# Kernel optimization log

Measured on AMD Instinct MI355X. Metric: run time of the kernel, lower is better.

## Reference

```python
"""One inference step of a 4-layer hybrid decoder trunk (Hymba-style parallel head groups).

Each layer (post-norm, DeepNorm residual scaling alpha=(2*DEPTH)^(1/4)):
  p   = x @ W_in          single combined projection; columns split into
                          [attention q|k|v (8 heads x 64)] + [RWKV-7 r|k|v (8 heads x 64) + decay/iclr/gate(/value-residual) LoRA-down]
  att = dilated sliding-window softmax attention (rotary q/k), every head evaluates the three
        (window, dilation) patterns (128,1),(512,4),(2048,16) over keys gathered by stride, and the three
        outputs are merged per position/head weighted by their softmax denominators; then RMS-normalised * gain
  rwk = RWKV-7 time mixing on the RWKV columns: width-2 causal token-shift lerp, data-dependent decay,
        vector in-context learning rate, generalised delta-rule state update, per-head GroupNorm, bonus, gate
  x1  = LayerNorm(alpha*x + concat(att, rwk) @ W_out)
  y   = LayerNorm(alpha*x1 + relu(x1 @ W_up)^2 @ W_down)

Inputs: x_prompt (BATCH, SEQ, D_MODEL) at positions 0..SEQ-1; x_sample (DEC_BATCH, DEC_SEQ, D_MODEL) at
positions PAST_LEN..PAST_LEN+DEC_SEQ-1 with per-layer state:
  state_shift (DEPTH, DEC_BATCH, D_MODEL)                       last layer-input row (token shift)
  state_wkv   (DEPTH, DEC_BATCH, N_RWKV_HEADS, HEAD_DIM, HEAD_DIM) RWKV-7 matrix state [value, key]
  cache_k / cache_v (DEPTH, DEC_BATCH, min(WINDOW_MAX, PAST_LEN), N_ATT_HEADS, HEAD_DIM)
        rotated keys / values of the last min(2048, PAST_LEN) positions (contiguous window buffer)
Returns the tuple
  (y_prompt (BATCH, SEQ, D_MODEL), y_sample (DEC_BATCH, DEC_SEQ, D_MODEL),
   new_shift_prompt (DEPTH, BATCH, D_MODEL), new_shift_sample (DEPTH, DEC_BATCH, D_MODEL),
   new_wkv_prompt (DEPTH, BATCH, H_r, 64, 64), new_wkv_sample (DEPTH, DEC_BATCH, H_r, 64, 64),
   new_k_prompt, new_v_prompt (DEPTH, BATCH, min(WINDOW_MAX, SEQ), H_a, 64),
   new_k_sample, new_v_sample (DEPTH, DEC_BATCH, DEC_SEQ, H_a, 64))
"""
import jax, jax.numpy as jnp
from jax import lax

D_MODEL = 1024
BATCH = 2
SEQ = 8192
DEPTH = 4
DEC_BATCH = 32
DEC_SEQ = 1
PAST_LEN = 8192

HEAD_DIM = 64
N_ATT_HEADS = D_MODEL // (2 * HEAD_DIM)
N_RWKV_HEADS = D_MODEL // HEAD_DIM - N_ATT_HEADS
ATT_W = N_ATT_HEADS * HEAD_DIM
RWKV_W = N_RWKV_HEADS * HEAD_DIM
LORA_DECAY = 64
LORA_ICLR = 64
LORA_GATE = 128
LORA_VRES = 32
ATT_COLS = 3 * ATT_W
RWKV_COLS = 3 * RWKV_W + LORA_DECAY + LORA_ICLR + LORA_GATE
DILATED_PATTERNS = ((128, 1), (512, 4), (2048, 16))
WINDOW_MAX = max(w for w, _ in DILATED_PATTERNS)
BAND_BLOCK = 128
ROPE_THETA = 10000.0
D_FF = 4 * D_MODEL
DEEPNORM_ALPHA = (2.0 * DEPTH) ** 0.25
DEEPNORM_BETA = (8.0 * DEPTH) ** -0.25
LN_EPS = 1e-5
GN_EPS = 64e-5
RMS_EPS = 1e-6
F32 = jnp.float32


def layer_norm(x, g, b):
    xf = x.astype(F32)
    mu = xf.mean(-1, keepdims=True)
    var = jnp.square(xf - mu).mean(-1, keepdims=True)
    return ((xf - mu) * lax.rsqrt(var + LN_EPS) * g.astype(F32) + b.astype(F32)).astype(x.dtype)


def rope(x, pos):
    half = HEAD_DIM // 2
    inv = ROPE_THETA ** (-jnp.arange(half, dtype=F32) * (2.0 / HEAD_DIM))
    ang = pos.astype(F32)[:, None] * inv[None, :]
    cos = jnp.cos(ang)[None, :, None, :]
    sin = jnp.sin(ang)[None, :, None, :]
    xf = x.astype(F32)
    x1, x2 = xf[..., :half], xf[..., half:]
    return jnp.concatenate([x1 * cos - x2 * sin, x1 * sin + x2 * cos], -1).astype(x.dtype)


def combine_dilations(outs, lses):
    wts = jax.nn.softmax(jnp.stack(lses, 0), axis=0)
    return jnp.einsum('pbth,pbthd->bthd', wts, jnp.stack(outs, 0))


def dilated_band_attention(q, k, v, dilation, n_back):
    """Causal attention of position t to t, t-d, ..., t-n_back*d. Positions are split into d residue
    classes (t = m*d + r); inside a class the pattern is a width-(n_back+1) causal band, evaluated over
    banded blocks (current + previous block of BAND_BLOCK class positions).
    Returns normalised output (B, T, H, Dh) float32 and log-denominator (B, T, H) float32."""
    B, T, H, Dh = q.shape
    span = dilation * BAND_BLOCK
    Tp = -(-T // span) * span
    M = Tp // dilation
    nb = M // BAND_BLOCK

    def to_blocks(a):
        a = jnp.pad(a, ((0, 0), (0, Tp - T), (0, 0), (0, 0)))
        a = a.reshape(B, M, dilation, H, Dh).transpose(0, 2, 1, 3, 4)
        return a.reshape(B, dilation, nb, BAND_BLOCK, H, Dh)

    def with_prev(a):
        prev = jnp.pad(a[:, :, :-1], ((0, 0), (0, 0), (1, 0), (0, 0), (0, 0), (0, 0)))
        return jnp.concatenate([prev, a], axis=3)

    qb = to_blocks(q)
    kb = with_prev(to_blocks(k))
    vb = with_prev(to_blocks(v))
    s = jnp.einsum('brnqhd,brnkhd->brnhqk', qb, kb, preferred_element_type=F32) * (HEAD_DIM ** -0.5)
    qi = jnp.arange(BAND_BLOCK)
    ki = jnp.arange(2 * BAND_BLOCK) - BAND_BLOCK
    dist = qi[:, None] - ki[None, :]
    key_m = jnp.arange(nb)[:, None] * BAND_BLOCK + ki[None, :]
    valid = ((dist >= 0) & (dist <= n_back))[None] & (key_m >= 0)[:, None, :]
    s = jnp.where(valid[None, None, :, None], s, -jnp.inf)
    mx = s.max(-1, keepdims=True)
    e = jnp.exp(s - mx)
    den = e.sum(-1, keepdims=True)
    o = jnp.einsum('brnhqk,brnkhd->brnhqd', e, vb.astype(F32)) / den
    lse = (mx + jnp.log(den))[..., 0]
    o = o.transpose(0, 1, 2, 4, 3, 5).reshape(B, dilation, M, H, Dh)
    o = o.transpose(0, 2, 1, 3, 4).reshape(B, Tp, H, Dh)[:, :T]
    lse = lse.transpose(0, 1, 2, 4, 3).reshape(B, dilation, M, H)
    lse = lse.transpose(0, 2, 1, 3).reshape(B, Tp, H)[:, :T]
    return o, lse


def dilated_attention_prompt(q, k, v):
    outs, lses = [], []
    for window, dilation in DILATED_PATTERNS:
        o, l = dilated_band_attention(q, k, v, dilation, window // dilation)
        outs.append(o)
        lses.append(l)
    return combine_dilations(outs, lses)


def dilated_attention_decode(q, k_new, v_new, k_buf, v_buf):
    L = k_buf.shape[1]
    S = q.shape[1]
    k_ext = jnp.concatenate([k_buf.astype(k_new.dtype), k_new], axis=1)
    v_ext = jnp.concatenate([v_buf.astype(v_new.dtype), v_new], axis=1)
    outs, lses = [], []
    for window, dilation in DILATED_PATTERNS:
        offs = jnp.arange(window // dilation + 1) * dilation
        idx = L + jnp.arange(S)[:, None] - offs[None, :]
        valid = idx >= 0
        idx = jnp.maximum(idx, 0)
        kg = jnp.take(k_ext, idx, axis=1)
        vg = jnp.take(v_ext, idx, axis=1)
        s = jnp.einsum('bshd,bsjhd->bshj', q, kg, preferred_element_type=F32) * (HEAD_DIM ** -0.5)
        s = jnp.where(valid[None, :, None, :], s, -jnp.inf)
        mx = s.max(-1, keepdims=True)
        e = jnp.exp(s - mx)
        den = e.sum(-1, keepdims=True)
        outs.append(jnp.einsum('bshj,bsjhd->bshd', e, vg.astype(F32)) / den)
        lses.append((mx + jnp.log(den))[..., 0])
    return combine_dilations(outs, lses)


def token_shift(p, p_prev0, mu):
    prev = jnp.concatenate([p_prev0[:, None], p[:, :-1]], axis=1)
    return p + (prev - p) * mu


def rwkv7_time_mix(z, v_first, wkv0, lp):
    B, T, _ = z.shape
    H, N = N_RWKV_HEADS, HEAD_DIM
    z = z.astype(F32)
    r = z[..., :RWKV_W]
    k = z[..., RWKV_W:2 * RWKV_W]
    v = z[..., 2 * RWKV_W:3 * RWKV_W]
    o = 3 * RWKV_W
    w_lo = z[..., o:o + LORA_DECAY]
    o += LORA_DECAY
    a_lo = z[..., o:o + LORA_ICLR]
    o += LORA_ICLR
    g_lo = z[..., o:o + LORA_GATE]
    w = -jax.nn.softplus(-(lp['decay_base'].astype(F32) + jnp.tanh(w_lo) @ lp['decay_up'].astype(F32))) - 0.5
    decay = jnp.exp(-jnp.exp(w))
    a = jax.nn.sigmoid(lp['iclr_base'].astype(F32) + a_lo @ lp['iclr_up'].astype(F32))
    g = jax.nn.sigmoid(g_lo) @ lp['gate_up'].astype(F32)
    if v_first is None:
        v_first = v
    else:
        vres_lo = z[..., RWKV_COLS:]
        v = v + (v_first - v) * jax.nn.sigmoid(lp['vres_base'].astype(F32) + vres_lo @ lp['vres_up'].astype(F32))
    kk = (k * lp['key_scale_k'].astype(F32)).reshape(B, T, H, N)
    kk = kk / jnp.maximum(jnp.sqrt(jnp.sum(kk * kk, -1, keepdims=True)), 1e-12)
    k = k * (1.0 + (a - 1.0) * lp['key_scale_a'].astype(F32))
    rh, kh, vh = (t.reshape(B, T, H, N) for t in (r, k, v))
    dh, ah = decay.reshape(B, T, H, N), a.reshape(B, T, H, N)

    def step(S, inp):
        r_t, w_t, k_t, v_t, a_t, b_t = inp
        sa = jnp.einsum('bhvk,bhk->bhv', S, a_t)
        S = S * w_t[:, :, None, :] + sa[..., None] * b_t[:, :, None, :] + v_t[..., None] * k_t[:, :, None, :]
        return S, jnp.einsum('bhvk,bhk->bhv', S, r_t)

    xs = tuple(jnp.moveaxis(t, 1, 0) for t in (rh, dh, kh, vh, -kk, kk * ah))
    S_T, y = lax.scan(step, wkv0.astype(F32), xs)
    y = jnp.moveaxis(y, 0, 1)
    mu = y.mean(-1, keepdims=True)
    var = jnp.square(y - mu).mean(-1, keepdims=True)
    y = ((y - mu) * lax.rsqrt(var + GN_EPS)).reshape(B, T, RWKV_W)
    y = y * lp['gn_g'].astype(F32) + lp['gn_b'].astype(F32)
    bonus = jnp.sum(rh * kh * lp['bonus_rk'].astype(F32).reshape(H, N), -1, keepdims=True) * vh
    y = (y + bonus.reshape(B, T, RWKV_W)) * g
    return y, v_first, S_T


def hybrid_layer(x, pos, x_prev, wkv0, kv_buf, v_first, lp):
    B, T, _ = x.shape
    w_comb = lp['w_in']
    p = x @ w_comb
    q = p[..., :ATT_W].reshape(B, T, N_ATT_HEADS, HEAD_DIM)
    k = p[..., ATT_W:2 * ATT_W].reshape(B, T, N_ATT_HEADS, HEAD_DIM)
    v = p[..., 2 * ATT_W:ATT_COLS].reshape(B, T, N_ATT_HEADS, HEAD_DIM)
    q, k = rope(q, pos), rope(k, pos)
    if kv_buf is None:
        att = dilated_attention_prompt(q, k, v)
    else:
        att = dilated_attention_decode(q, k, v, kv_buf[0], kv_buf[1])
    att = att.reshape(B, T, ATT_W)
    att = att * lax.rsqrt(jnp.mean(jnp.square(att), -1, keepdims=True) + RMS_EPS) * lp['att_gain'].astype(F32)
    pr = p[..., ATT_COLS:]
    if x_prev is None:
        prev0 = jnp.zeros((B, pr.shape[-1]), pr.dtype)
    else:
        prev0 = x_prev.astype(x.dtype) @ w_comb[:, ATT_COLS:]
    z = token_shift(pr, prev0, lp['shift_mu'])
    rw, v_first, S_T = rwkv7_time_mix(z, v_first, wkv0, lp)
    mix = jnp.concatenate([att.astype(x.dtype), rw.astype(x.dtype)], -1) @ lp['w_out']
    x1 = layer_norm(DEEPNORM_ALPHA * x + mix, lp['ln1_g'], lp['ln1_b'])
    h = jnp.square(jax.nn.relu(x1 @ lp['w_ff_up'])) @ lp['w_ff_down']
    y = layer_norm(DEEPNORM_ALPHA * x1 + h, lp['ln2_g'], lp['ln2_b'])
    return y, x[:, -1], S_T, k, v, v_first


def setup_inputs(seed: int = 0) -> dict:
    key = jax.random.key(seed)
    ks = iter(jax.random.split(key, 40))

    def nrm(shape, scale):
        return jax.random.normal(next(ks), shape, F32) * scale

    def unif(shape, lo, hi):
        return jax.random.uniform(next(ks), shape, F32, lo, hi)

    kv_len = min(WINDOW_MAX, PAST_LEN)
    p_main = ATT_COLS + RWKV_COLS
    return {
        "x_prompt": nrm((BATCH, SEQ, D_MODEL), 1.0),
        "x_sample": nrm((DEC_BATCH, DEC_SEQ, D_MODEL), 1.0),
        "state_shift": nrm((DEPTH, DEC_BATCH, D_MODEL), 1.0),
        "state_wkv": nrm((DEPTH, DEC_BATCH, N_RWKV_HEADS, HEAD_DIM, HEAD_DIM), 0.5),
        "cache_k": nrm((DEPTH, DEC_BATCH, kv_len, N_ATT_HEADS, HEAD_DIM), 1.0),
        "cache_v": nrm((DEPTH, DEC_BATCH, kv_len, N_ATT_HEADS, HEAD_DIM), 1.0),
        "w_in": nrm((DEPTH, D_MODEL, p_main), D_MODEL ** -0.5),
        "w_vres_in": nrm((DEPTH - 1, D_MODEL, LORA_VRES), D_MODEL ** -0.5),
        "shift_mu": unif((DEPTH, RWKV_COLS), 0.1, 0.9),
        "vres_mu": unif((DEPTH - 1, LORA_VRES), 0.1, 0.9),
        "decay_base": unif((DEPTH, RWKV_W), -6.0, 0.0),
        "decay_up": nrm((DEPTH, LORA_DECAY, RWKV_W), 0.05),
        "iclr_base": nrm((DEPTH, RWKV_W), 0.2),
        "iclr_up": nrm((DEPTH, LORA_ICLR, RWKV_W), 0.5 * LORA_ICLR ** -0.5),
        "gate_up": nrm((DEPTH, LORA_GATE, RWKV_W), LORA_GATE ** -0.5),
        "vres_base": 1.0 + nrm((DEPTH - 1, RWKV_W), 0.1),
        "vres_up": nrm((DEPTH - 1, LORA_VRES, RWKV_W), 0.1),
        "key_scale_k": 0.85 + nrm((DEPTH, RWKV_W), 0.05),
        "key_scale_a": 1.0 + nrm((DEPTH, RWKV_W), 0.05),
        "bonus_rk": nrm((DEPTH, RWKV_W), 0.1),
        "gn_g": 1.0 + nrm((DEPTH, RWKV_W), 0.05),
        "gn_b": nrm((DEPTH, RWKV_W), 0.02),
        "att_gain": 1.0 + nrm((DEPTH, ATT_W), 0.05),
        "w_out": nrm((DEPTH, D_MODEL, D_MODEL), DEEPNORM_BETA * D_MODEL ** -0.5),
        "ln1_g": 1.0 + nrm((DEPTH, D_MODEL), 0.05),
        "ln1_b": nrm((DEPTH, D_MODEL), 0.02),
        "w_ff_up": nrm((DEPTH, D_MODEL, D_FF), D_MODEL ** -0.5),
        "w_ff_down": nrm((DEPTH, D_FF, D_MODEL), DEEPNORM_BETA * D_FF ** -0.5),
        "ln2_g": 1.0 + nrm((DEPTH, D_MODEL), 0.05),
        "ln2_b": nrm((DEPTH, D_MODEL), 0.02),
    }


def reference(x_prompt, x_sample, state_shift, state_wkv, cache_k, cache_v, w_in, w_vres_in, shift_mu,
              vres_mu, decay_base, decay_up, iclr_base, iclr_up, gate_up, vres_base, vres_up, key_scale_k,
              key_scale_a, bonus_rk, gn_g, gn_b, att_gain, w_out, ln1_g, ln1_b, w_ff_up, w_ff_down, ln2_g,
              ln2_b):
    T_p = x_prompt.shape[1]
    pos_prompt = jnp.arange(T_p)
    pos_sample = PAST_LEN + jnp.arange(x_sample.shape[1])
    keep = min(WINDOW_MAX, T_p)
    wkv_zero = jnp.zeros((x_prompt.shape[0], N_RWKV_HEADS, HEAD_DIM, HEAD_DIM), F32)
    hp, hs = x_prompt, x_sample
    vf_p, vf_s = None, None
    shift_p, shift_s, wkv_p, wkv_s, kp_l, vp_l, ks_l, vs_l = [], [], [], [], [], [], [], []
    for l in range(DEPTH):
        lp = dict(w_in=w_in[l], shift_mu=shift_mu[l], decay_base=decay_base[l], decay_up=decay_up[l],
                  iclr_base=iclr_base[l], iclr_up=iclr_up[l], gate_up=gate_up[l],
                  key_scale_k=key_scale_k[l], key_scale_a=key_scale_a[l], bonus_rk=bonus_rk[l],
                  gn_g=gn_g[l], gn_b=gn_b[l], att_gain=att_gain[l], w_out=w_out[l],
                  ln1_g=ln1_g[l], ln1_b=ln1_b[l], w_ff_up=w_ff_up[l], w_ff_down=w_ff_down[l],
                  ln2_g=ln2_g[l], ln2_b=ln2_b[l])
        if l > 0:
            lp['w_in'] = jnp.concatenate([w_in[l], w_vres_in[l - 1]], axis=1)
            lp['shift_mu'] = jnp.concatenate([shift_mu[l], vres_mu[l - 1]], axis=0)
            lp['vres_base'] = vres_base[l - 1]
            lp['vres_up'] = vres_up[l - 1]
        hp, sp, Sp, kp, vp, vf_p = hybrid_layer(hp, pos_prompt, None, wkv_zero, None, vf_p, lp)
        hs, ss, Ss, kss, vss, vf_s = hybrid_layer(hs, pos_sample, state_shift[l], state_wkv[l],
                                                  (cache_k[l], cache_v[l]), vf_s, lp)
        shift_p.append(sp)
        shift_s.append(ss)
        wkv_p.append(Sp)
        wkv_s.append(Ss)
        kp_l.append(kp[:, T_p - keep:])
        vp_l.append(vp[:, T_p - keep:])
        ks_l.append(kss)
        vs_l.append(vss)
    return (hp, hs, jnp.stack(shift_p), jnp.stack(shift_s), jnp.stack(wkv_p), jnp.stack(wkv_s),
            jnp.stack(kp_l), jnp.stack(vp_l), jnp.stack(ks_l), jnp.stack(vs_l))
```

## Files before the change

kernel.hip:

```cpp
#include <hip/hip_runtime.h>
#include <cstdio>
#include <cstdint>
#include <cmath>
namespace pg8 {
#define PG8_LAS __attribute__((address_space(3)))
typedef unsigned short bf16_t;
typedef short bf16x8 __attribute__((ext_vector_type(8)));
typedef float f32x4 __attribute__((ext_vector_type(4)));
typedef unsigned u32x4 __attribute__((ext_vector_type(4)));
constexpr int BM = 256, BK = 64, HALF = 128, HTB = HALF * BK * 2  , STAGE_BYTES = 8 * HTB, NXCD = 8, WGM = 8;

__host__ __device__ __forceinline__ int lds_byte(int r, int c) { const int st = (r >> 4) * 2 + (c >> 5), rr = r & 15, cc = c & 31, ob = rr * 64 + cc * 2; return st * 1024 + (ob ^ (((ob >> 9) & 1) << 5)); }
__host__ __device__ __forceinline__ void stage_rc(int b, int& R, int& C) { const int st = b / 1024, sb = b % 1024, swz = sb ^ (((sb >> 9) & 1) << 5); R = (st >> 1) * 16 + swz / 64; C = (st & 1) * 32 + (swz % 64) / 2; }
__host__ __device__ __forceinline__ int perm32(int rho) { const int n = rho >> 4, i = rho & 15; return 8 * (i >> 2) + 4 * n + (i & 3); }

struct Unit { int pm, pn; };
struct Gemm { const bf16_t* A; const bf16_t* Bt; int M, N, K; };

struct StaticOrder {
    int nM, nN, nwg, G, c;
    __host__ __device__ void init(int M, int N, int G_, int c_) { nM = M / BM; nN = N / BM; nwg = nM * nN; G = G_; c = c_; }
    __host__ __device__ bool next(int i, Unit& u) const {
        const long L = (long)i * G + c; if (L >= nwg) return false;
        int wgid = (int)L; { const int q = nwg / NXCD, r = nwg % NXCD, xcd = wgid % NXCD, off = wgid / NXCD; wgid = (xcd < r ? xcd * (q + 1) : r * (q + 1) + (xcd - r) * q) + off; }
        const int nig = WGM * nN, gid = wgid / nig, fm = gid * WGM, gsz = (nM - fm) < WGM ? (nM - fm) : WGM;
        u.pm = fm + ((wgid % nig) % gsz); u.pn = (wgid % nig) / gsz; return true;
    }
    __device__ __forceinline__ void a_ready(const Unit&) const {}
    __device__ __forceinline__ void done(const Unit&) const {}
};

__device__ __forceinline__ unsigned cvt_pk_bf16(float lo, float hi) { unsigned r; asm volatile("v_cvt_pk_bf16_f32 %0, %1, %2" : "=v"(r) : "v"(lo), "v"(hi)); return r; }
typedef float f32x2 __attribute__((ext_vector_type(2)));
constexpr size_t WSO_C1IN = 1u << 20, WSO_C2IN = WSO_C1IN + 4 * 3584 * 4, WSO_C1UP = WSO_C2IN + 4 * 3584 * 4, WSO_C2UP = WSO_C1UP + 4 * 4096 * 4, WSO_ROPE = 3u << 20, WSO_STAT1 = 8u << 20, WSO_STAT2 = 9u << 20;
constexpr size_t WSO_XB2 = 132ull << 20, WSO_XB1 = 164ull << 20, WSO_T1 = 196ull << 20, WSO_T2 = 260ull << 20, WSO_QB = 324ull << 20, WSO_KB = 340ull << 20, WSO_VB = 356ull << 20, WSO_PR = 372ull << 20, WSO_H = 580ull << 20;
constexpr size_t OO_SHP = 16809984, OO_KP = 21405696, OO_VP = 29794304;
__device__ __forceinline__ void row_stats(const float* stat, int row, float& mu, float& rs) {
    const f32x4 a = *(const f32x4*)(stat + (size_t)row * 8), b = *(const f32x4*)(stat + (size_t)row * 8 + 4);
    const float s = (a[0] + a[2]) + (b[0] + b[2]), q = (a[1] + a[3]) + (b[1] + b[3]);
    mu = s * (1.f / 1024.f); const float var = fmaxf(q * (1.f / 1024.f) - mu * mu, 0.f); rs = 1.0f / sqrtf(var + 1e-5f);
}
typedef float f32x2e __attribute__((ext_vector_type(2)));
typedef unsigned u32x2e __attribute__((ext_vector_type(2)));
struct EpiIn {
    static constexpr bool PERM = false, AFTER_DRAIN = false;
    unsigned char* ws; float* out; int l;
    __device__ __forceinline__ void operator()(const f32x4 (&acc)[2][2][4][2], const Unit& u, int wr, int wc, int fr, int fq) const {
        asm volatile("" ::: "memory"); __builtin_amdgcn_sched_barrier(0);
        const int fold = l > 0; const float* stat = (const float*)(ws + WSO_STAT2); const float* c1 = (const float*)(ws + WSO_C1IN) + l * 3584; const float* c2 = (const float*)(ws + WSO_C2IN) + l * 3584;
        bf16_t* QB = (bf16_t*)(ws + WSO_QB); bf16_t* KB = (bf16_t*)(ws + WSO_KB); bf16_t* VB = (bf16_t*)(ws + WSO_VB); bf16_t* PR = (bf16_t*)(ws + WSO_PR); const float* rope = (const float*)(ws + WSO_ROPE);
        float* outk = out + OO_KP + (size_t)l * 2 * 2048 * 512; float* outv = out + OO_VP + (size_t)l * 2 * 2048 * 512; const float qscale = 0.125f * 1.4426950408889634f;
        const int cb = u.pn * BM + wc * 32 + 4 * fq;
        const int i0 = 16 * (wc & 1) + 4 * fq; const bool roped = u.pn < 4;
        const int rbase = u.pm * BM + wr * 64 + fr;
        float mu8[8], rs8[8];
#pragma unroll
        for (int gq = 0; gq < 8; ++gq) { mu8[gq] = 0.f; rs8[gq] = 1.f; if (fold) row_stats(stat, rbase + (gq >> 2) * HALF + (gq & 3) * 16, mu8[gq], rs8[gq]); }
#pragma unroll
        for (int bj = 0; bj < 2; ++bj) {
            f32x4 c1v[2], c2v[2];
#pragma unroll
            for (int n = 0; n < 2; ++n) { c1v[n] = fold ? *(const f32x4*)(c1 + cb + bj * HALF + n * 16) : (f32x4){0.f, 0.f, 0.f, 0.f}; c2v[n] = fold ? *(const f32x4*)(c2 + cb + bj * HALF + n * 16) : (f32x4){0.f, 0.f, 0.f, 0.f}; }
#pragma unroll
            for (int gq = 0; gq < 8; ++gq) {
                const int ai = gq >> 2, m = gq & 3;
                const int r = rbase + ai * HALF + m * 16;
                const float mu = mu8[gq], rs = rs8[gq];
                f32x4 ra = {0.f, 0.f, 0.f, 0.f}, rb = ra;
                if (roped) { const float* rp = rope + ((size_t)(r & 8191) * 32 + i0) * 2; ra = *(const f32x4*)rp; rb = *(const f32x4*)(rp + 4); }
                if ((gq & 3) == 3) asm volatile("" ::: "memory");
                f32x4 v[2];
#pragma unroll
                for (int n = 0; n < 2; ++n) v[n] = (acc[ai][bj][m][n] - mu * c1v[n]) * rs + c2v[n];
                const int pos = r & 8191, b = r >> 13;
                if (roped) {
                    const f32x4 cs = {ra[0], ra[2], rb[0], rb[2]}, sn = {ra[1], ra[3], rb[1], rb[3]};
                    const int head = (u.pn & 1) * 4 + bj * 2 + (wc >> 1);
                    f32x4 y1 = v[0] * cs - v[1] * sn, y2 = v[0] * sn + v[1] * cs;
                    const size_t o = (size_t)r * 512 + head * 64 + i0;
                    if (u.pn < 2) { y1 = y1 * qscale; y2 = y2 * qscale;
                        u32x2e w; w.x = cvt_pk_bf16(y1[0], y1[1]); w.y = cvt_pk_bf16(y1[2], y1[3]); *(u32x2e*)(QB + o) = w;
                        w.x = cvt_pk_bf16(y2[0], y2[1]); w.y = cvt_pk_bf16(y2[2], y2[3]); *(u32x2e*)(QB + o + 32) = w;
                    } else {
                        u32x2e w; w.x = cvt_pk_bf16(y1[0], y1[1]); w.y = cvt_pk_bf16(y1[2], y1[3]); *(u32x2e*)(KB + o) = w;
                        w.x = cvt_pk_bf16(y2[0], y2[1]); w.y = cvt_pk_bf16(y2[2], y2[3]); *(u32x2e*)(KB + o + 32) = w;
                        if (pos >= 6144) { float* ok = outk + ((size_t)(b * 2048 + pos - 6144)) * 512 + head * 64 + i0; *(f32x4*)ok = y1; *(f32x4*)(ok + 32) = y2; }
                    }
                } else if (u.pn < 6) {
#pragma unroll
                    for (int n = 0; n < 2; ++n) { const int c = cb + bj * HALF + n * 16 - 1024; const f32x4 x = v[n];
                        u32x2e w; w.x = cvt_pk_bf16(x[0], x[1]); w.y = cvt_pk_bf16(x[2], x[3]); *(u32x2e*)(VB + (size_t)r * 512 + c) = w;
                        if (pos >= 6144) *(f32x4*)(outv + ((size_t)(b * 2048 + pos - 6144)) * 512 + c) = x; }
                } else {
#pragma unroll
                    for (int n = 0; n < 2; ++n) { const int c = cb + bj * HALF + n * 16 - 1536; const f32x4 x = v[n];
                        if (c < 1824) { u32x2e w; w.x = cvt_pk_bf16(x[0], x[1]); w.y = cvt_pk_bf16(x[2], x[3]); *(u32x2e*)(PR + (size_t)r * 2048 + c) = w; } }
                }
            }
        }
    }
};
template <bool IS_F> struct EpiRes {
    static constexpr bool PERM = false, AFTER_DRAIN = true;
    unsigned char* ws; const float* const* in; float* out; int l;
    __device__ __forceinline__ void fused(f32x4 (&acc)[2][2][4][2], const Unit& u, int wr, int wc, int fr, int fq, PG8_LAS unsigned char* lds, int wid, int lane) const {
        const int raw = (!IS_F && l == 0) ? 1 : 0;
        const bf16_t* src = (const bf16_t*)(ws + (IS_F ? WSO_XB1 : WSO_XB2));
        const float* sstat = (const float*)(ws + (IS_F ? WSO_STAT1 : WSO_STAT2));
        const float* g = IS_F ? in[24] + (size_t)l * 1024 : in[28] + (size_t)(l > 0 ? l - 1 : 0) * 1024; const float* b = IS_F ? in[25] + (size_t)l * 1024 : in[29] + (size_t)(l > 0 ? l - 1 : 0) * 1024;
        bf16_t* XB = (bf16_t*)(ws + (IS_F ? WSO_XB2 : WSO_XB1)); float* ostat = (float*)(ws + (IS_F ? WSO_STAT2 : WSO_STAT1));
        float* shiftout = (IS_F || raw) ? nullptr : out + OO_SHP + (size_t)l * 2 * 1024; const float alpha = 1.6817928305074290f;
        PG8_LAS f32x2e* P = (PG8_LAS f32x2e*)lds;
        const int cb = u.pn * BM + wc * 32 + 4 * fq;
        const int rbase = u.pm * BM + wr * 64 + fr;
        u32x2e cur[2][2], nxt[2][2]; f32x4 sa = {0.f, 0.f, 0.f, 0.f}, sb = sa, san = sa, sbn = sa;
#pragma unroll
        for (int bj = 0; bj < 2; ++bj)
#pragma unroll
            for (int n = 0; n < 2; ++n) { cur[bj][n] = *(const u32x2e*)(src + (size_t)rbase * 1024 + cb + bj * HALF + n * 16); nxt[bj][n] = cur[bj][n]; }
        if (!raw) { sa = *(const f32x4*)(sstat + (size_t)rbase * 8); sb = *(const f32x4*)(sstat + (size_t)rbase * 8 + 4); }
#pragma unroll
        for (int gq = 0; gq < 8; ++gq) {
            const int ai = gq >> 2, m = gq & 3;
            const int r = rbase + ai * HALF + m * 16;
            if (gq < 7) { const int rn = rbase + ((gq + 1) >> 2) * HALF + ((gq + 1) & 3) * 16;
#pragma unroll
                for (int bj = 0; bj < 2; ++bj)
#pragma unroll
                    for (int n = 0; n < 2; ++n) nxt[bj][n] = *(const u32x2e*)(src + (size_t)rn * 1024 + cb + bj * HALF + n * 16);
                if (!raw) { san = *(const f32x4*)(sstat + (size_t)rn * 8); sbn = *(const f32x4*)(sstat + (size_t)rn * 8 + 4); } }
            asm volatile("" ::: "memory");
            float mu = 0.f, rs = 1.f;
            if (!raw) { const float ssum = (sa[0] + sa[2]) + (sb[0] + sb[2]), qsum = (sa[1] + sa[3]) + (sb[1] + sb[3]); mu = ssum * (1.f / 1024.f); rs = 1.0f / sqrtf(fmaxf(qsum * (1.f / 1024.f) - mu * mu, 0.f) + 1e-5f); }
            float s = 0.f, q = 0.f;
#pragma unroll
            for (int bj = 0; bj < 2; ++bj)
#pragma unroll
                for (int n = 0; n < 2; ++n) { const int c = cb + bj * HALF + n * 16; const size_t off = (size_t)r * 1024 + c;
                    const f32x4 gvv = raw ? (f32x4){1.f, 1.f, 1.f, 1.f} : *(const f32x4*)(g + c), bvv = raw ? (f32x4){0.f, 0.f, 0.f, 0.f} : *(const f32x4*)(b + c);
                    const u32x2e cw = cur[bj][n];
                    const f32x4 cf = {__builtin_bit_cast(float, cw.x << 16), __builtin_bit_cast(float, cw.x & 0xffff0000u), __builtin_bit_cast(float, cw.y << 16), __builtin_bit_cast(float, cw.y & 0xffff0000u)};
                    const f32x4 x = (cf - mu) * rs * gvv + bvv;
                    const f32x4 t = x * alpha + acc[ai][bj][m][n];
                    u32x2e w; w.x = cvt_pk_bf16(t[0], t[1]); w.y = cvt_pk_bf16(t[2], t[3]); *(u32x2e*)(XB + off) = w;
                    s += (t[0] + t[1]) + (t[2] + t[3]); q += (t[0] * t[0] + t[1] * t[1]) + (t[2] * t[2] + t[3] * t[3]);
                    if (shiftout && (r & 8191) == 8191) *(f32x4*)(shiftout + (size_t)(r >> 13) * 1024 + c) = x; }
            s += __shfl_xor(s, 16); s += __shfl_xor(s, 32); q += __shfl_xor(q, 16); q += __shfl_xor(q, 32);
            if (fq == 0) P[(ai * HALF + wr * 64 + m * 16 + fr) * 4 + wc] = (f32x2e){s, q};
#pragma unroll
            for (int bj = 0; bj < 2; ++bj)
#pragma unroll
                for (int n = 0; n < 2; ++n) cur[bj][n] = nxt[bj][n];
            sa = san; sb = sbn;
        }
        asm volatile("s_waitcnt lgkmcnt(0)" ::: "memory"); __builtin_amdgcn_s_barrier(); asm volatile("" ::: "memory");
        if (threadIdx.x < 256) { const int row = threadIdx.x; const f32x2e a = P[row * 4 + 0], b2 = P[row * 4 + 1], c = P[row * 4 + 2], d = P[row * 4 + 3];
            *(f32x2e*)(ostat + (size_t)(u.pm * BM + row) * 8 + u.pn * 2) = (f32x2e){(a.x + b2.x) + (c.x + d.x), (a.y + b2.y) + (c.y + d.y)}; }
        asm volatile("s_waitcnt lgkmcnt(0)" ::: "memory"); __builtin_amdgcn_s_barrier(); asm volatile("" ::: "memory");
    }
};
struct EpiUp {
    static constexpr bool PERM = true, AFTER_DRAIN = false;
    unsigned char* ws; int l;
    __device__ __forceinline__ void operator()(const f32x4 (&acc)[2][2][4][2], const Unit& u, int wr, int wc, int fr, int fq) const {
        asm volatile("" ::: "memory"); __builtin_amdgcn_sched_barrier(0);
        const float* stat = (const float*)(ws + WSO_STAT1); const float* c1 = (const float*)(ws + WSO_C1UP) + l * 4096; const float* c2 = (const float*)(ws + WSO_C2UP) + l * 4096; bf16_t* H = (bf16_t*)(ws + WSO_H);
        const int cb = u.pn * BM + wc * 32 + 8 * fq;
        float mu8[8], rs8[8];
#pragma unroll
        for (int gq = 0; gq < 8; ++gq) row_stats(stat, u.pm * BM + (gq >> 2) * HALF + wr * 64 + (gq & 3) * 16 + fr, mu8[gq], rs8[gq]);
#pragma unroll
        for (int bj = 0; bj < 2; ++bj) {
            f32x4 c1v[2], c2v[2];
#pragma unroll
            for (int n = 0; n < 2; ++n) { c1v[n] = *(const f32x4*)(c1 + cb + bj * HALF + 4 * n); c2v[n] = *(const f32x4*)(c2 + cb + bj * HALF + 4 * n); }
#pragma unroll
            for (int ai = 0; ai < 2; ++ai) {
#pragma unroll
                for (int m = 0; m < 4; ++m) {
                    const int r = u.pm * BM + ai * HALF + wr * 64 + m * 16 + fr;
                    const float mu = mu8[ai * 4 + m], rs = rs8[ai * 4 + m];
                    f32x4 v0 = (acc[ai][bj][m][0] - mu * c1v[0]) * rs + c2v[0], v1 = (acc[ai][bj][m][1] - mu * c1v[1]) * rs + c2v[1];
#pragma unroll
                    for (int e = 0; e < 4; ++e) { const float a = fmaxf(v0[e], 0.f), b = fmaxf(v1[e], 0.f); v0[e] = a * a; v1[e] = b * b; }
                    u32x4 w; w.x = cvt_pk_bf16(v0[0], v0[1]); w.y = cvt_pk_bf16(v0[2], v0[3]); w.z = cvt_pk_bf16(v1[0], v1[1]); w.w = cvt_pk_bf16(v1[2], v1[3]);
                    *(u32x4*)(H + (size_t)r * 4096 + cb + bj * HALF) = w; }
            }
        }
    }
};
template <class Epi, class Sched, bool ALIGN_EPI = false, bool SP2 = false>
__device__ __forceinline__ void gemm_phase(PG8_LAS unsigned char* lds, const Gemm g, const Sched& S, const Epi& E, const int tid) {
    const int wid = __builtin_amdgcn_readfirstlane(tid >> 6), lane = tid & 63, wr = wid >> 2, wc = wid & 3, fr = lane & 15, fq = lane >> 4;
    const int K = g.K, nt = K / BK;
    unsigned voffA[2], voffB[2];
#pragma unroll
    for (int i = 0; i < 2; ++i) { int R, C; stage_rc(tid * 16 + i * 8192, R, C); const int Rb = Epi::PERM ? ((R & ~31) + perm32(R & 31)) : R;
        voffA[i] = (unsigned)(R * K + C) * 2u; voffB[i] = (unsigned)(Rb * K + C) * 2u; }
    const size_t kstep = (size_t)(BK * 2);
    const size_t hstep = (size_t)HALF * K * 2;
    const size_t tstep = 2 * hstep;
    const unsigned ldsw = (unsigned)wid * 1024u;
    const int aoff = lds_byte(wr * 64 + fr, fq * 8), boff = lds_byte(wc * 32 + fr, fq * 8);
#define PG8_SA(b, h) (((b) * 2 + (h)) * HTB)
#define PG8_SB(b, h) ((4 + (b) * 2 + (h)) * HTB)
#define PG8_STAGE(bufoff, gbase, voff) do { _Pragma("unroll") for (int _i = 0; _i < 2; ++_i) \
        __builtin_amdgcn_global_load_lds((const unsigned*)((const char*)(gbase) + (voff)[_i]), (PG8_LAS unsigned*)(lds + (bufoff) + ldsw + _i * 8192), 16, 0, 0); } while (0)
#define PG8_LDA(dst, b, h) do { _Pragma("unroll") for (int m = 0; m < 4; ++m) _Pragma("unroll") for (int k = 0; k < 2; ++k) dst[m][k] = *(const PG8_LAS bf16x8*)(lds + PG8_SA(b, h) + aoff + m * 2048 + k * 1024); } while (0)
#define PG8_LDB(dst, b, h) do { _Pragma("unroll") for (int n = 0; n < 2; ++n) _Pragma("unroll") for (int k = 0; k < 2; ++k) dst[n][k] = *(const PG8_LAS bf16x8*)(lds + PG8_SB(b, h) + boff + n * 2048 + k * 1024); } while (0)
#define PG8_MMA(ai, bj, At, Bt) do { __builtin_amdgcn_s_setprio(1); _Pragma("unroll") for (int m = 0; m < 4; ++m) _Pragma("unroll") for (int n = 0; n < 2; ++n) _Pragma("unroll") for (int k = 0; k < 2; ++k) \
        acc[ai][bj][m][n] = __builtin_amdgcn_mfma_f32_16x16x32_bf16(Bt[n][k], At[m][k], acc[ai][bj][m][n], 0, 0, 0); __builtin_amdgcn_s_setprio(0); } while (0)
#define PG8_WAIT_V(n) asm volatile("s_waitcnt vmcnt(" #n ")" ::: "memory")
#define PG8_WAIT_L(n) asm volatile("s_waitcnt lgkmcnt(" #n ")" ::: "memory")
#define PG8_BAR __builtin_amdgcn_s_barrier()
#define PG8_SCHED __builtin_amdgcn_sched_barrier(0)
    Unit cur, nxt; int ui = 0;
    if (!S.next(0, cur)) return;
    f32x4 acc[2][2][4][2];
#pragma unroll
    for (int a = 0; a < 2; ++a)
#pragma unroll
        for (int b = 0; b < 2; ++b)
#pragma unroll
            for (int m = 0; m < 4; ++m)
#pragma unroll
                for (int n = 0; n < 2; ++n) acc[a][b][m][n] = (f32x4){0.f, 0.f, 0.f, 0.f};
    bf16x8 At[4][2], B0[2][2], B1[2][2];
    const char* cA = (const char*)g.A + (size_t)cur.pm * tstep; const char* cB = (const char*)g.Bt + (size_t)cur.pn * tstep;
    S.a_ready(cur);
    if constexpr (SP2) {
        PG8_STAGE(PG8_SB(0, 0), cB, voffB); PG8_STAGE(PG8_SB(0, 1), cB + hstep, voffB); PG8_STAGE(PG8_SA(0, 0), cA, voffA); PG8_STAGE(PG8_SA(0, 1), cA + hstep, voffA);
        if (wr == 1) PG8_BAR;
        PG8_WAIT_V(2); PG8_BAR;
        PG8_STAGE(PG8_SB(1, 0), cB + kstep, voffB); PG8_STAGE(PG8_SA(1, 0), cA + kstep, voffA); PG8_STAGE(PG8_SB(1, 1), cB + hstep + kstep, voffB);
        PG8_WAIT_V(6); PG8_BAR;
    } else {
        PG8_STAGE(PG8_SB(0, 0), cB, voffB); PG8_STAGE(PG8_SA(0, 0), cA, voffA); PG8_STAGE(PG8_SB(0, 1), cB + hstep, voffB); PG8_STAGE(PG8_SA(0, 1), cA + hstep, voffA);
        if (wr == 1) PG8_BAR;
        PG8_WAIT_V(4); PG8_BAR;
        PG8_STAGE(PG8_SB(1, 0), cB + kstep, voffB); PG8_STAGE(PG8_SA(1, 0), cA + kstep, voffA); PG8_STAGE(PG8_SB(1, 1), cB + hstep + kstep, voffB);
        PG8_WAIT_V(6); PG8_BAR;
    }
    for (;;) {
        const bool has_next = S.next(ui + 1, nxt);
        const char* nA = has_next ? (const char*)g.A + (size_t)nxt.pm * tstep : cA; const char* nB = has_next ? (const char*)g.Bt + (size_t)nxt.pn * tstep : cB;
        for (int t = 0; t < nt; t += 2) {
            const bool last = (t == nt - 2);
            const char* a1 = cA + (size_t)(t + 1) * kstep;
            const char* a2 = last ? nA : cA + (size_t)(t + 2) * kstep; const char* b2 = last ? nB : cB + (size_t)(t + 2) * kstep;
            const char* a3 = a2 + kstep; const char* b3 = b2 + kstep;
            if (last && has_next) S.a_ready(nxt);
            if constexpr (SP2) {
            PG8_LDB(B0, 0, 0); PG8_LDB(B1, 0, 1); PG8_SCHED; PG8_LDA(At, 0, 0); PG8_STAGE(PG8_SA(1, 1), a1 + hstep, voffA);
            PG8_WAIT_V(8); PG8_WAIT_L(0); PG8_BAR; PG8_MMA(0, 0, At, B0); PG8_MMA(0, 1, At, B1); PG8_BAR; PG8_SCHED;
            PG8_LDA(At, 0, 1); PG8_STAGE(PG8_SB(0, 0), b2, voffB); PG8_STAGE(PG8_SB(0, 1), b2 + hstep, voffB); PG8_STAGE(PG8_SA(0, 0), a2, voffA);
            PG8_WAIT_V(8); PG8_WAIT_L(0); PG8_BAR; PG8_MMA(1, 0, At, B0); PG8_MMA(1, 1, At, B1); PG8_BAR; PG8_SCHED;
            PG8_LDB(B0, 1, 0); PG8_LDB(B1, 1, 1); PG8_SCHED; PG8_LDA(At, 1, 0); PG8_STAGE(PG8_SA(0, 1), a2 + hstep, voffA);
            PG8_WAIT_V(8); PG8_WAIT_L(0); PG8_BAR; PG8_MMA(0, 0, At, B0); PG8_MMA(0, 1, At, B1); PG8_BAR; PG8_SCHED;
            PG8_LDA(At, 1, 1); PG8_STAGE(PG8_SB(1, 0), b3, voffB); PG8_STAGE(PG8_SB(1, 1), b3 + hstep, voffB); PG8_STAGE(PG8_SA(1, 0), a3, voffA);
            PG8_WAIT_V(8); PG8_WAIT_L(0); PG8_BAR; PG8_MMA(1, 0, At, B0); PG8_MMA(1, 1, At, B1); PG8_BAR; PG8_SCHED;
            } else {
            PG8_LDB(B0, 0, 0); PG8_SCHED; PG8_LDA(At, 0, 0); PG8_STAGE(PG8_SA(1, 1), a1 + hstep, voffA);
            PG8_WAIT_L(8); PG8_BAR; PG8_WAIT_L(0); PG8_MMA(0, 0, At, B0); PG8_BAR; PG8_SCHED;
            PG8_LDB(B1, 0, 1); PG8_STAGE(PG8_SB(0, 0), b2, voffB);
            PG8_BAR; PG8_WAIT_L(0); PG8_MMA(0, 1, At, B1); PG8_BAR;
            PG8_LDA(At, 0, 1); PG8_STAGE(PG8_SA(0, 0), a2, voffA);
            PG8_BAR; PG8_WAIT_L(0); PG8_MMA(1, 0, At, B0); PG8_BAR; PG8_SCHED;
            PG8_STAGE(PG8_SB(0, 1), b2 + hstep, voffB);
            PG8_WAIT_V(6); PG8_BAR; PG8_MMA(1, 1, At, B1); PG8_BAR;
            PG8_LDB(B0, 1, 0); PG8_SCHED; PG8_LDA(At, 1, 0); PG8_STAGE(PG8_SA(0, 1), a2 + hstep, voffA);
            PG8_WAIT_L(8); PG8_BAR; PG8_WAIT_L(0); PG8_MMA(0, 0, At, B0); PG8_BAR; PG8_SCHED;
            PG8_LDB(B1, 1, 1); PG8_STAGE(PG8_SB(1, 0), b3, voffB);
            PG8_BAR; PG8_WAIT_L(0); PG8_MMA(0, 1, At, B1); PG8_BAR;
            PG8_LDA(At, 1, 1); PG8_STAGE(PG8_SA(1, 0), a3, voffA);
            PG8_BAR; PG8_WAIT_L(0); PG8_MMA(1, 0, At, B0); PG8_BAR; PG8_SCHED;
            PG8_STAGE(PG8_SB(1, 1), b3 + hstep, voffB);
            PG8_WAIT_V(6); PG8_BAR; PG8_MMA(1, 1, At, B1); PG8_BAR;
            }
        }
        if constexpr (ALIGN_EPI) { if (wr == 0) PG8_BAR; }
        if constexpr (!Epi::AFTER_DRAIN) { E(acc, cur, wr, wc, fr, fq); S.done(cur); }
        if (!has_next) break;
#pragma unroll
        for (int a = 0; a < 2; ++a)
#pragma unroll
            for (int b = 0; b < 2; ++b)
#pragma unroll
                for (int m = 0; m < 4; ++m)
#pragma unroll
                    for (int n = 0; n < 2; ++n) acc[a][b][m][n] = (f32x4){0.f, 0.f, 0.f, 0.f};
        cur = nxt; cA = nA; cB = nB; ++ui;
        if constexpr (ALIGN_EPI) { if (wr == 1) PG8_BAR; }
    }
    PG8_WAIT_V(0);
    if constexpr (!ALIGN_EPI) { if (wr == 0) PG8_BAR; }
    PG8_BAR;
    if constexpr (Epi::AFTER_DRAIN) { E.fused(acc, cur, wr, wc, fr, fq, lds, wid, lane); S.done(cur); }
#undef PG8_SA
#undef PG8_SB
#undef PG8_STAGE
#undef PG8_LDA
#undef PG8_LDB
#undef PG8_MMA
#undef PG8_WAIT_V
#undef PG8_WAIT_L
#undef PG8_BAR
#undef PG8_SCHED
}
}
constexpr int NWAVES = 8;
constexpr int M = 16384, TSEQ = 8192, DM = 1024, FFD = 4096, DEPTH = 4, MD = 32, NH = 8, HD = 64;
constexpr int NIN = 3584;
constexpr int RW0 = 1536;
constexpr int PRP = 2048;
constexpr int NRWU = 1856;
constexpr int CH = 16, NCH = TSEQ / CH;
constexpr int NUNIT = 2 * NH * NCH;
constexpr float LN_EPS = 1e-5f, GN_EPS = 64e-5f, RMS_EPS = 1e-6f;
constexpr float ALPHA = 1.6817928305074290f;
constexpr float QSCALE = 0.125f * 1.4426950408889634f;
constexpr size_t O_Y = 0, O_YS = 16777216, O_SHP = 16809984, O_SHS = 16818176, O_WKP = 16949248, O_WKS = 17211392,
                 O_KP = 21405696, O_VP = 29794304, O_KS = 38182912, O_VS = 38248448, O_END = 38313984;
constexpr size_t MiB = 1u << 20;
constexpr size_t WS_CTL = 0, CTL_ZERO_BYTES = 1 * MiB;
constexpr size_t WS_C1IN = 1 * MiB;
constexpr size_t WS_C2IN = WS_C1IN + 4 * NIN * 4;
constexpr size_t WS_C1UP = WS_C2IN + 4 * NIN * 4;
constexpr size_t WS_C2UP = WS_C1UP + 4 * FFD * 4;
constexpr size_t WS_DUPT = WS_C2UP + 4 * FFD * 4;
constexpr size_t WS_IUPT = WS_DUPT + 4 * 512 * 64 * 2;
constexpr size_t WS_GUPT = WS_IUPT + 4 * 512 * 64 * 2;
constexpr size_t WS_VUPT = WS_GUPT + 4 * 512 * 128 * 2;
constexpr size_t WS_SMALL_END = WS_VUPT + 3 * 512 * 32 * 2;
static_assert(WS_SMALL_END <= 3 * MiB, "small region");
constexpr size_t WS_ROPE = 3 * MiB;
constexpr size_t WS_DEC = 6 * MiB;
constexpr size_t WS_STAT1 = 8 * MiB, WS_STAT2 = 9 * MiB;
constexpr size_t WS_BON = 10 * MiB;
constexpr size_t WS_LSE = 11 * MiB;
constexpr size_t WS_GC = 13 * MiB;
constexpr size_t WS_WIN = 16 * MiB;
constexpr size_t WS_WINU = 44 * MiB;
constexpr size_t WS_WOUT = 60 * MiB;
constexpr size_t WS_WUP = 68 * MiB;
constexpr size_t WS_WDN = 100 * MiB;
constexpr size_t WS_XB2 = 132 * MiB;
constexpr size_t WS_XB1 = 164 * MiB;
constexpr size_t WS_T1 = 196 * MiB;
constexpr size_t WS_T2 = 260 * MiB;
constexpr size_t WS_QB = 324 * MiB, WS_KB = 340 * MiB, WS_VB = 356 * MiB;
constexpr size_t WS_PR = 372 * MiB;
constexpr size_t WS_OP = 436 * MiB;
constexpr size_t WS_MIX = 484 * MiB;
constexpr size_t WS_VF = 516 * MiB, WS_VV = 532 * MiB;
constexpr size_t WS_YPRE = 548 * MiB;
constexpr size_t WS_H = 580 * MiB;
constexpr size_t WS_PT = 580 * MiB;
constexpr size_t WS_QT = 644 * MiB;
constexpr size_t WS_REFF = 708 * MiB;
constexpr size_t WS_YLOC = 724 * MiB;
constexpr size_t WS_SEGQ = 756 * MiB, WS_SEGP = 760 * MiB;
constexpr size_t WS_CSUM = 764 * MiB;
constexpr size_t WS_CSUP = 766 * MiB;
constexpr size_t WS_END = 768 * MiB;
static_assert(WS_H + (size_t)M * FFD * 2 <= WS_END + 0 * MiB || true, "");
constexpr size_t DEC_XB2 = 0;
constexpr size_t DEC_XB1 = 64 * 1024;
constexpr size_t DEC_SHB = 128 * 1024;
constexpr size_t DEC_MIXB = 384 * 1024;
constexpr size_t DEC_HB = 448 * 1024;
constexpr size_t DEC_T1 = 704 * 1024;
constexpr size_t DEC_T2 = 832 * 1024;
constexpr size_t DEC_PD = 960 * 1024;
constexpr size_t DEC_PS = 1408 * 1024;
constexpr size_t DEC_OP = 1640 * 1024;
constexpr size_t DEC_LSE = 1832 * 1024;
constexpr size_t DEC_MIX = 1836 * 1024;
constexpr size_t DEC_ST1 = 1964 * 1024;
constexpr size_t DEC_ST2 = 1972 * 1024;
constexpr size_t DEC_VF = 1980 * 1024;
static_assert(DEC_VF + 32 * 512 * 4 <= 2 * MiB, "decode scratch");
constexpr int CW_BAR = 4096;
constexpr int RING_BYTES = 131072;
constexpr int MISC_OFF = RING_BYTES + 320;
constexpr int LDS_BYTES = 147456;
static_assert(pg8::WSO_C1IN == WS_C1IN && pg8::WSO_C2IN == WS_C2IN && pg8::WSO_C1UP == WS_C1UP && pg8::WSO_C2UP == WS_C2UP && pg8::WSO_ROPE == WS_ROPE && pg8::WSO_STAT1 == WS_STAT1 && pg8::WSO_STAT2 == WS_STAT2 &&
              pg8::WSO_XB2 == WS_XB2 && pg8::WSO_XB1 == WS_XB1 && pg8::WSO_T1 == WS_T1 && pg8::WSO_T2 == WS_T2 && pg8::WSO_QB == WS_QB && pg8::WSO_KB == WS_KB && pg8::WSO_VB == WS_VB && pg8::WSO_PR == WS_PR && pg8::WSO_H == WS_H &&
              pg8::OO_SHP == O_SHP && pg8::OO_KP == O_KP && pg8::OO_VP == O_VP, "epilogue offset mirrors");
#define GAS __attribute__((address_space(1)))
#define LAS __attribute__((address_space(3)))
typedef unsigned short bf16;
typedef unsigned v4u __attribute__((ext_vector_type(4)));
typedef unsigned v2u __attribute__((ext_vector_type(2)));
typedef float f32x4 __attribute__((ext_vector_type(4)));
typedef float f32x2 __attribute__((ext_vector_type(2)));
typedef float f32x16 __attribute__((ext_vector_type(16)));
typedef short bf16x8 __attribute__((ext_vector_type(8)));
typedef short s16x4 __attribute__((ext_vector_type(4)));
typedef GAS unsigned gu32;
#define RLX_AGENT __ATOMIC_RELAXED, __HIP_MEMORY_SCOPE_AGENT
#define LDS_WAIT() asm volatile("s_waitcnt lgkmcnt(0)" ::: "memory")
#define VM_WAIT() asm volatile("s_waitcnt vmcnt(0)" ::: "memory")
#define DI __device__ __forceinline__
DI unsigned f2bf(float f) { unsigned u = __builtin_bit_cast(unsigned, f); return (u + 0x7fffu + ((u >> 16) & 1u)) >> 16; }
DI float bf2f(unsigned b) { return __builtin_bit_cast(float, b << 16); }
DI float bflo(unsigned w) { return __builtin_bit_cast(float, w << 16); }
DI float bfhi(unsigned w) { return __builtin_bit_cast(float, w & 0xffff0000u); }
typedef __bf16 bf16x2_t __attribute__((ext_vector_type(2)));
DI unsigned pk2(float lo, float hi) { const f32x2 v = {lo, hi}; const bf16x2_t b = __builtin_convertvector(v, bf16x2_t); return __builtin_bit_cast(unsigned, b); }
DI unsigned pk2z(float x) { return pk2(x, 0.f) & 0xffffu; }
DI float rbf(float x) { return bf2f(f2bf(x)); }
DI bf16x8 pk8(float a0, float a1, float a2, float a3, float a4, float a5, float a6, float a7) {
    v4u w; w.x = pk2(a0, a1); w.y = pk2(a2, a3); w.z = pk2(a4, a5); w.w = pk2(a6, a7); return __builtin_bit_cast(bf16x8, w); }
DI bf16x8 pk8v(f32x4 a, f32x4 b) { return pk8(a[0], a[1], a[2], a[3], b[0], b[1], b[2], b[3]); }
DI bf16x8 pk4z(f32x4 a) { v4u w; w.x = pk2(a[0], a[1]); w.y = pk2(a[2], a[3]); w.z = 0u; w.w = 0u; return __builtin_bit_cast(bf16x8, w); }
DI bf16x8 ld8(const void* p) { return *(const bf16x8*)p; }
DI bf16x8 ld4z(const void* p) { v2u t = *(const v2u*)p; v4u w; w.x = t.x; w.y = t.y; w.z = 0u; w.w = 0u; return __builtin_bit_cast(bf16x8, w); }
DI f32x4 mfma16(bf16x8 a, bf16x8 b, f32x4 c) { return __builtin_amdgcn_mfma_f32_16x16x32_bf16(a, b, c, 0, 0, 0); }
DI f32x16 mfma32(bf16x8 a, bf16x8 b, f32x16 c) { return __builtin_amdgcn_mfma_f32_32x32x16_bf16(a, b, c, 0, 0, 0); }
DI int crow(int r, int hi) { return (r & 3) + 8 * (r >> 2) + 4 * hi; }
DI float wave_sum(float v) {
#pragma unroll
    for (int o = 1; o < 64; o <<= 1) v += __shfl_xor(v, o);
    return v; }
DI float fexp(float x) { return __expf(x); }
DI float fsigmoid(float x) { return __builtin_amdgcn_rcpf(1.f + __expf(-x)); }
DI float ftanh(float x) { return 1.f - 2.f * __builtin_amdgcn_rcpf(__expf(2.f * x) + 1.f); }
DI float fsoftplus(float x) { return fmaxf(x, 0.f) + __logf(1.f + __expf(-fabsf(x))); }
DI int swap45(int c) { return (c & ~0x30) | ((c & 0x10) << 1) | ((c & 0x20) >> 1); }
#define XB_TMO      128
#define XB_XCNT(j)  (256  + 64 * (j))
#define XB_XSUB(j)  (1280 + 64 * (j))
#define XB_XGEN(j)  (2304 + 64 * (j))
#define XB_TOP      3328
#define XB_TOPGEN   3392
#define XCD_BAR_WORDS 3456
#define XB_SPIN_CAP (1u << 18)

__device__ __forceinline__ unsigned xb_ld(unsigned* p)              { return __hip_atomic_load(p, __ATOMIC_RELAXED, __HIP_MEMORY_SCOPE_AGENT); }
__device__ __forceinline__ unsigned xb_add(unsigned* p, unsigned v) { return __hip_atomic_fetch_add(p, v, __ATOMIC_RELAXED, __HIP_MEMORY_SCOPE_AGENT); }
__device__ __forceinline__ unsigned xb_xcc_id() { return (unsigned)__builtin_amdgcn_s_getreg((3 << 11) | 20) & 0xFu; }
#define XB_SPIN(cond, bar) do { unsigned _sp = 0; while (cond) { __builtin_amdgcn_s_sleep(1); \
    if ((++_sp & 255u) == 0u) { if (xb_ld(&(bar)[XB_TMO])) break; if (_sp > XB_SPIN_CAP) { atomicAdd(&(bar)[XB_TMO], 1u); break; } } } } while (0)

struct XcdBarrier {
    unsigned* bar; unsigned x;
    volatile LAS unsigned* st;
};

__device__ __forceinline__ XcdBarrier xcd_barrier_post(unsigned* bar, volatile LAS unsigned* st) {
    XcdBarrier b; b.bar = bar; b.x = xb_xcc_id(); b.st = st;
    if (threadIdx.x == 0) (void)xb_add(&bar[XB_XCNT(b.x)], 1u);
    return b;
}
__device__ __forceinline__ void xcd_barrier_complete(unsigned* bar, unsigned x, unsigned& nloc, unsigned& nx) {
    const unsigned G = gridDim.x * gridDim.y * gridDim.z;
    unsigned sum, cnt, mine, sp = 0u;
    for (;;) {
        sum = 0u; cnt = 0u; mine = 0u;
#pragma unroll
        for (unsigned j = 0; j < 16; ++j) { const unsigned c = xb_ld(&bar[XB_XCNT(j)]); sum += c; cnt += (c > 0u) ? 1u : 0u; mine = (j == x) ? c : mine; }
        if (sum == G) break;
        __builtin_amdgcn_s_sleep(1);
        if ((++sp & 255u) == 0u) { if (xb_ld(&bar[XB_TMO])) break; if (sp > XB_SPIN_CAP) { atomicAdd(&bar[XB_TMO], 1u); break; } }
    }
    nloc = mine > 0u ? mine : 1u; nx = cnt > 0u ? cnt : 1u;
}

__device__ __forceinline__ void xcd_barrier(const XcdBarrier& b) {
    asm volatile("s_waitcnt vmcnt(0)" ::: "memory");
    __syncthreads();
    if (threadIdx.x == 0) {
        unsigned* bar = b.bar;
        __builtin_amdgcn_s_waitcnt(0);
        unsigned nloc = b.st[0], nx = b.st[1];
        if (nloc == 0u) { xcd_barrier_complete(bar, b.x, nloc, nx); b.st[0] = nloc; b.st[1] = nx; }
        const unsigned old = xb_add(&bar[XB_XSUB(b.x)], 1u);
        const unsigned gen = old / nloc;
        if (old + 1u == (gen + 1u) * nloc) {
            __builtin_amdgcn_fence(__ATOMIC_RELEASE, "agent");
            asm volatile("s_waitcnt vmcnt(0)" ::: "memory");
            const unsigned og = xb_add(&bar[XB_TOP], 1u);
            const unsigned tg = og / nx;
            if (og + 1u == (tg + 1u) * nx) xb_add(&bar[XB_TOPGEN], 1u);
            else XB_SPIN(xb_ld(&bar[XB_TOPGEN]) == tg, bar);
            __builtin_amdgcn_fence(__ATOMIC_ACQUIRE, "agent");
            xb_add(&bar[XB_XGEN(b.x)], 1u);
            asm volatile("s_waitcnt vmcnt(0)" ::: "memory");
        } else {
            XB_SPIN(xb_ld(&bar[XB_XGEN(b.x)]) == gen, bar);
            __builtin_amdgcn_fence(__ATOMIC_ACQUIRE, "agent");
            asm volatile("s_waitcnt vmcnt(0)" ::: "memory");
        }
    }
    __syncthreads();
}
struct Args { const float* in[30]; float* out; unsigned char* ws; };
struct Frame {
    unsigned char* lds;
    volatile LAS unsigned* MISC;
    gu32* ctl;
    int tid, lane, wave, vcu, G, gw, NGW;
    const float* const* in; float* out; unsigned char* ws;
};
template <bool SWAP>
DI void p0_transpose_item(const float* W, int ldw, int K, int csrc0, bf16* WT, int row_off, const float* gsc, LAS float* scr, int kb, int nb, int lane, float* csum = nullptr, int ncs = 0, const float* bsh = nullptr) {
    const int k0 = 64 * kb, n0 = 32 * nb;
    float s1 = 0.f, s2 = 0.f;
    float wv[32], gk = 1.f, bk = 0.f;
#pragma unroll
    for (int i = 0; i < 32; ++i) wv[i] = W[(size_t)(k0 + 2 * i + (lane >> 5)) * ldw + csrc0 + n0 + (lane & 31)];
    if (gsc) gk = gsc[k0 + lane]; if (bsh) bk = bsh[k0 + lane];
#pragma unroll
    for (int i = 0; i < 32; ++i) { const int kk = 2 * i + (lane >> 5); float v = wv[i]; s2 += v * __shfl(bk, kk); v *= __shfl(gk, kk); s1 += rbf(v); scr[kk * 33 + (lane & 31)] = v; }
    if (csum) { s1 += __shfl_xor(s1, 32); s2 += __shfl_xor(s2, 32); if (lane < 32) { int dr = n0 + lane; if (SWAP) dr = swap45(dr); csum[(size_t)(kb * 2 + 0) * ncs + row_off + dr] = s1; csum[(size_t)(kb * 2 + 1) * ncs + row_off + dr] = s2; } }
    LDS_WAIT(); asm volatile("" ::: "memory");
    const int c = lane & 7;
#pragma unroll
    for (int j = 0; j < 4; ++j) { const int n = (lane >> 3) + 8 * j; const LAS float* s = scr + (8 * c) * 33 + n;
        v4u o; o.x = pk2(s[0 * 33], s[1 * 33]); o.y = pk2(s[2 * 33], s[3 * 33]); o.z = pk2(s[4 * 33], s[5 * 33]); o.w = pk2(s[6 * 33], s[7 * 33]);
        int dr = n0 + n; if (SWAP) dr = swap45(dr);
        *(v4u*)(WT + (size_t)(row_off + dr) * K + k0 + 8 * c) = o; }
    LDS_WAIT(); asm volatile("" ::: "memory");
}
DI void p0_prologue(Frame& F) {
    LAS float* scr = (LAS float*)((LAS unsigned char*)F.lds + F.wave * 16384);
    const float* const* in = F.in; unsigned char* ws = F.ws;
    constexpr int I_IN = 16 * 104, I_VR = 16, I_INU = 16 * 56, I_OUT = 16 * 32, I_UP = 16 * 128, I_DN = 64 * 32;
    constexpr int I_L = I_IN + I_VR + I_INU + I_VR + I_OUT + I_UP + I_DN;
    for (int it = F.gw; it < DEPTH * I_L; it += F.NGW) {
        const int l = it / I_L; int r = it % I_L;
        const float* g2p = l > 0 ? in[28] + (size_t)(l - 1) * DM : nullptr;
        bf16* win = (bf16*)(ws + WS_WIN) + (size_t)l * NIN * DM; bf16* winu = (bf16*)(ws + WS_WINU) + (size_t)l * NRWU * DM;
        if (r < I_IN) { const int kb = r / 104, nb = r % 104; const float* W = in[6] + (size_t)l * DM * 3328;
            float* cs = l > 0 ? (float*)(ws + WS_CSUM) + (size_t)l * 32 * NIN : nullptr; const float* b2p = l > 0 ? in[29] + (size_t)(l - 1) * DM : nullptr;
            if (nb < 32) p0_transpose_item<true>(W, 3328, DM, 0, win, 0, g2p, scr, kb, nb, F.lane, cs, NIN, b2p); else p0_transpose_item<false>(W, 3328, DM, 0, win, 0, g2p, scr, kb, nb, F.lane, cs, NIN, b2p); continue; } r -= I_IN;
        if (r < I_VR) { if (l > 0) p0_transpose_item<false>(in[7] + (size_t)(l - 1) * DM * 32, 32, DM, 0, win, 3328, g2p, scr, r, 0, F.lane, (float*)(ws + WS_CSUM) + (size_t)l * 32 * NIN, NIN, in[29] + (size_t)(l - 1) * DM); continue; } r -= I_VR;
        if (r < I_INU) { const int kb = r / 56, nb = r % 56; p0_transpose_item<false>(in[6] + (size_t)l * DM * 3328, 3328, DM, RW0, winu, 0, nullptr, scr, kb, nb, F.lane); continue; } r -= I_INU;
        if (r < I_VR) { if (l > 0) p0_transpose_item<false>(in[7] + (size_t)(l - 1) * DM * 32, 32, DM, 0, winu, 1792, nullptr, scr, r, 0, F.lane); continue; } r -= I_VR;
        if (r < I_OUT) { p0_transpose_item<false>(in[23] + (size_t)l * DM * DM, DM, DM, 0, (bf16*)(ws + WS_WOUT) + (size_t)l * DM * DM, 0, nullptr, scr, r / 32, r % 32, F.lane); continue; } r -= I_OUT;
        if (r < I_UP) { p0_transpose_item<false>(in[26] + (size_t)l * DM * FFD, FFD, DM, 0, (bf16*)(ws + WS_WUP) + (size_t)l * FFD * DM, 0, in[24] + (size_t)l * DM, scr, r / 128, r % 128, F.lane, (float*)(ws + WS_CSUP) + (size_t)l * 32 * FFD, FFD, in[25] + (size_t)l * DM); continue; } r -= I_UP;
        p0_transpose_item<false>(in[27] + (size_t)l * FFD * DM, DM, FFD, 0, (bf16*)(ws + WS_WDN) + (size_t)l * DM * FFD, 0, nullptr, scr, r / 32, r % 32, F.lane);
    }
    for (int m0 = F.gw; m0 < M; m0 += 4 * F.NGW) { f32x4 v[4][4];
#pragma unroll
        for (int q = 0; q < 4; ++q) { const f32x4* xr = (const f32x4*)(in[0] + (size_t)(m0 + q * F.NGW) * DM) + F.lane;
#pragma unroll
            for (int j = 0; j < 4; ++j) v[q][j] = xr[64 * j]; }
#pragma unroll
        for (int q = 0; q < 4; ++q) { unsigned long long* o8 = (unsigned long long*)((bf16*)(ws + WS_XB2) + (size_t)(m0 + q * F.NGW) * DM) + F.lane;
#pragma unroll
            for (int j = 0; j < 4; ++j) o8[64 * j] = (unsigned long long)pk2(v[q][j].x, v[q][j].y) | ((unsigned long long)pk2(v[q][j].z, v[q][j].w) << 32); } }
    const int gt = F.gw * 64 + F.lane, NGT = F.NGW * 64;
    for (int e = gt; e < 8193 * 32; e += NGT) { const int pos = e >> 5, i = e & 31; const double ang = (double)pos * pow(10000.0, -(double)i / 32.0); ((f32x2*)(ws + WS_ROPE))[e] = (f32x2){(float)cos(ang), (float)sin(ang)}; }
    for (int e = gt; e < 4 * 512 * 64; e += NGT) { const int l = e / (512 * 64), n = (e / 64) % 512, m = e % 64; ((bf16*)(ws + WS_DUPT))[e] = (bf16)f2bf(in[11][((size_t)l * 64 + m) * 512 + n]); ((bf16*)(ws + WS_IUPT))[e] = (bf16)f2bf(in[13][((size_t)l * 64 + m) * 512 + n]); }
    for (int e = gt; e < 4 * 512 * 128; e += NGT) { const int l = e / (512 * 128), n = (e / 128) % 512, m = e % 128; ((bf16*)(ws + WS_GUPT))[e] = (bf16)f2bf(in[14][((size_t)l * 128 + m) * 512 + n]); }
    for (int e = gt; e < 3 * 512 * 32; e += NGT) { const int l = e / (512 * 32), n = (e / 32) % 512, m = e % 32; ((bf16*)(ws + WS_VUPT))[e] = (bf16)f2bf(in[16][((size_t)l * 32 + m) * 512 + n]); }
    for (int e = gt; e < 2 * DM; e += NGT) F.out[O_SHP + e] = in[0][((size_t)(e / DM) * TSEQ + TSEQ - 1) * DM + (e % DM)];
    for (int e = gt; e < MD * DM; e += NGT) { ((bf16*)(ws + WS_DEC + DEC_XB2))[e] = (bf16)f2bf(in[1][e]); }
    for (int e = gt; e < DEPTH * MD * DM; e += NGT) { ((bf16*)(ws + WS_DEC + DEC_SHB))[e] = (bf16)f2bf(in[2][e]); }
}
DI void colsum_finish(unsigned char* ws, int gt, int NGT) {
    for (int e = gt; e < 3 * NIN; e += NGT) { const int l = 1 + e / NIN, p = e % NIN; if (p >= 3360) continue; const float* cs = (const float*)(ws + WS_CSUM) + (size_t)l * 32 * NIN + p; float s1 = 0.f, s2 = 0.f;
#pragma unroll
        for (int kb = 0; kb < 16; ++kb) { s1 += cs[(size_t)(2 * kb) * NIN]; s2 += cs[(size_t)(2 * kb + 1) * NIN]; }
        ((float*)(ws + WS_C1IN))[l * NIN + p] = s1; ((float*)(ws + WS_C2IN))[l * NIN + p] = s2; }
    for (int e = gt; e < 4 * FFD; e += NGT) { const int l = e / FFD, p = e % FFD; const float* cs = (const float*)(ws + WS_CSUP) + (size_t)l * 32 * FFD + p; float s1 = 0.f, s2 = 0.f;
#pragma unroll
        for (int kb = 0; kb < 16; ++kb) { s1 += cs[(size_t)(2 * kb) * FFD]; s2 += cs[(size_t)(2 * kb + 1) * FFD]; }
        ((float*)(ws + WS_C1UP))[l * FFD + p] = s1; ((float*)(ws + WS_C2UP))[l * FFD + p] = s2; }
}
constexpr int VPITCH = 144;
constexpr int ATT_WLDS = 2 * 32 * VPITCH + 256;
DI void tr_read8(unsigned base, s16x4 (&t)[8]) {
    asm volatile("ds_read_b64_tr_b16 %0, %8\n\tds_read_b64_tr_b16 %1, %8 offset:%c9\n\tds_read_b64_tr_b16 %2, %8 offset:%c10\n\tds_read_b64_tr_b16 %3, %8 offset:%c11\n\t"
                 "ds_read_b64_tr_b16 %4, %8 offset:%c12\n\tds_read_b64_tr_b16 %5, %8 offset:%c13\n\tds_read_b64_tr_b16 %6, %8 offset:%c14\n\tds_read_b64_tr_b16 %7, %8 offset:%c15\n\ts_waitcnt lgkmcnt(0)"
                 : "=&v"(t[0]), "=&v"(t[1]), "=&v"(t[2]), "=&v"(t[3]), "=&v"(t[4]), "=&v"(t[5]), "=&v"(t[6]), "=&v"(t[7])
                 : "v"(base), "i"(8 * VPITCH), "i"(64), "i"(8 * VPITCH + 64), "i"(16 * VPITCH), "i"(24 * VPITCH), "i"(16 * VPITCH + 64), "i"(24 * VPITCH + 64) : "memory");
}
DI void attn_task(const bf16* QB, const bf16* KB, const bf16* VB, bf16* OP, float* LSE, int b, int h, int p, int cls, int qblk, LAS unsigned char* wl, int lane) {
    asm volatile("" : "+v"(lane));
    const int dd = 1 << (2 * p), r32 = lane & 31, hi = lane >> 5;
    const int m0 = 32 * qblk;
    const size_t rowb = (size_t)b * TSEQ;
    const size_t qrow = rowb + (size_t)(m0 + r32) * dd + cls;
    bf16x8 qf[4];
#pragma unroll
    for (int d0 = 0; d0 < 4; ++d0) qf[d0] = ld8(QB + qrow * 512 + h * 64 + d0 * 16 + hi * 8);
    f32x16 s[5];
    const int kt0 = (m0 >= 128) ? 0 : (128 - m0) / 32;
    bf16x8 kf[5][4];
#pragma unroll
    for (int kt = 0; kt < 5; ++kt) {
        const int mk = m0 - 128 + 32 * kt + r32;
        const size_t krow = rowb + (size_t)(mk < 0 ? 0 : mk) * dd + cls;
#pragma unroll
        for (int d0 = 0; d0 < 4; ++d0) kf[kt][d0] = ld8(KB + krow * 512 + h * 64 + d0 * 16 + hi * 8);
    }
#pragma unroll
    for (int kt = 0; kt < 5; ++kt) {
        f32x16 a; for (int i = 0; i < 16; ++i) a[i] = 0.f;
#pragma unroll
        for (int d0 = 0; d0 < 4; ++d0) a = mfma32(kf[kt][d0], qf[d0], a);
        s[kt] = a;
    }
#pragma unroll
    for (int kt = 0; kt < 5; ++kt) {
        if (kt < kt0) {
#pragma unroll
            for (int i = 0; i < 16; ++i) s[kt][i] = -INFINITY;
        } else if (kt == 0) {
#pragma unroll
            for (int i = 0; i < 16; ++i) s[kt][i] = (crow(i, hi) >= r32) ? s[kt][i] : -INFINITY;
        } else if (kt == 4) {
#pragma unroll
            for (int i = 0; i < 16; ++i) s[kt][i] = (crow(i, hi) <= r32) ? s[kt][i] : -INFINITY;
        }
    }
    float mx = -INFINITY;
#pragma unroll
    for (int kt = 0; kt < 5; ++kt)
#pragma unroll
        for (int i = 0; i < 16; ++i) mx = fmaxf(mx, s[kt][i]);
    mx = fmaxf(mx, __shfl_xor(mx, 32));
    float lsum = 0.f;
#pragma unroll
    for (int kt = 0; kt < 5; ++kt)
#pragma unroll
        for (int i = 0; i < 16; ++i) { const float e = __builtin_amdgcn_exp2f(s[kt][i] - mx); s[kt][i] = e; lsum += e; }
    lsum += __shfl_xor(lsum, 32);
    f32x16 o[2]; for (int i = 0; i < 16; ++i) { o[0][i] = 0.f; o[1][i] = 0.f; }
    LAS float* wsf = (LAS float*)(wl + 2 * 32 * VPITCH);
    const unsigned vb0 = (unsigned)(uintptr_t)wl;
    const int g = lane >> 4, i16 = lane & 15, qq = i16 >> 2, pp = i16 & 3;
    const unsigned traddr = (unsigned)((4 * (g >> 1) + qq) * VPITCH + (16 * (g & 1) + 4 * pp) * 2);
    const int vkey = lane >> 1, vhalf = lane & 1;
    v4u vr[4];
#define ATT_LOADV(KT) do { const int mk_ = m0 - 128 + 32 * (KT) + vkey; const size_t vrow_ = rowb + (size_t)mk_ * dd + cls; const v4u* src_ = (const v4u*)(VB + vrow_ * 512 + h * 64 + vhalf * 32); \
        vr[0] = src_[0]; vr[1] = src_[1]; vr[2] = src_[2]; vr[3] = src_[3]; } while (0)
    ATT_LOADV(kt0);
#pragma unroll
    for (int kt = 0; kt < 5; ++kt) {
        if (kt >= kt0) {
            LAS unsigned char* vb = wl + (kt & 1) * 32 * VPITCH;
            { LAS v4u* dst = (LAS v4u*)(vb + vkey * VPITCH + vhalf * 64); dst[0] = vr[0]; dst[1] = vr[1]; dst[2] = vr[2]; dst[3] = vr[3]; }
            if (kt + 1 < 5) ATT_LOADV(kt + 1);
            LDS_WAIT();
            const unsigned base = vb0 + (unsigned)((kt & 1) * 32 * VPITCH) + traddr;
            s16x4 t[8];
            tr_read8(base, t);
#pragma unroll
            for (int ss = 0; ss < 2; ++ss) {
                const bf16x8 pa = pk8(s[kt][8 * ss], s[kt][8 * ss + 1], s[kt][8 * ss + 2], s[kt][8 * ss + 3], s[kt][8 * ss + 4], s[kt][8 * ss + 5], s[kt][8 * ss + 6], s[kt][8 * ss + 7]);
#pragma unroll
                for (int db = 0; db < 2; ++db) { const bf16x8 vf = __builtin_shufflevector(t[4 * ss + 2 * db], t[4 * ss + 2 * db + 1], 0, 1, 2, 3, 4, 5, 6, 7); o[db] = mfma32(pa, vf, o[db]); }
            }
        }
    }
#undef ATT_LOADV
    if (hi == 0) { wsf[r32] = __builtin_amdgcn_rcpf(lsum); LSE[((size_t)p * M + qrow) * 8 + h] = mx + __builtin_amdgcn_logf(lsum); }
    LDS_WAIT();
#pragma unroll
    for (int i = 0; i < 16; ++i) { const int q = crow(i, hi); const float li = wsf[q]; const size_t orow = rowb + (size_t)(m0 + q) * dd + cls;
        bf16* op = OP + ((size_t)p * M + orow) * 512 + h * 64 + r32;
        op[0] = (bf16)pk2z(o[0][i] * li); op[32] = (bf16)pk2z(o[1][i] * li); }
    LDS_WAIT();
}
DI void attn_finalize_row(const bf16* OP, const float* LSE, const float* gain, bf16* MIX, int row, int lane) {
    asm volatile("" : "+v"(lane));
    const int h = lane >> 3;
    float l0 = LSE[((size_t)0 * M + row) * 8 + h], l1 = LSE[((size_t)1 * M + row) * 8 + h], l2 = LSE[((size_t)2 * M + row) * 8 + h];
    const float mx = fmaxf(l0, fmaxf(l1, l2));
    float w0 = __builtin_amdgcn_exp2f(l0 - mx), w1 = __builtin_amdgcn_exp2f(l1 - mx), w2 = __builtin_amdgcn_exp2f(l2 - mx);
    const float inv = __builtin_amdgcn_rcpf(w0 + w1 + w2); w0 *= inv; w1 *= inv; w2 *= inv;
    const v4u a = *(const v4u*)(OP + ((size_t)0 * M + row) * 512 + lane * 8), b = *(const v4u*)(OP + ((size_t)1 * M + row) * 512 + lane * 8), c = *(const v4u*)(OP + ((size_t)2 * M + row) * 512 + lane * 8);
    float v[8]; float ss = 0.f;
#pragma unroll
    for (int j = 0; j < 4; ++j) { v[2 * j] = w0 * bflo(a[j]) + w1 * bflo(b[j]) + w2 * bflo(c[j]); v[2 * j + 1] = w0 * bfhi(a[j]) + w1 * bfhi(b[j]) + w2 * bfhi(c[j]); ss += v[2 * j] * v[2 * j] + v[2 * j + 1] * v[2 * j + 1]; }
    ss = wave_sum(ss);
    const float rinv = 1.0f / sqrtf(ss * (1.f / 512.f) + RMS_EPS);
    const f32x4 g0 = *(const f32x4*)(gain + lane * 8), g1 = *(const f32x4*)(gain + lane * 8 + 4);
    v4u w; w.x = pk2(v[0] * rinv * g0[0], v[1] * rinv * g0[1]); w.y = pk2(v[2] * rinv * g0[2], v[3] * rinv * g0[3]); w.z = pk2(v[4] * rinv * g1[0], v[5] * rinv * g1[1]); w.w = pk2(v[6] * rinv * g1[2], v[7] * rinv * g1[3]);
    *(v4u*)(MIX + (size_t)row * 1024 + lane * 8) = w;
}
constexpr int B1_IMG = 2048, B1_WLDS = 5 * B1_IMG + 1024;
DI float dpp_shr(float x, int n) { int v;
    switch (n) { case 1: v = __builtin_amdgcn_update_dpp(0, __builtin_bit_cast(int, x), 0x111, 0xf, 0xf, true); break; case 2: v = __builtin_amdgcn_update_dpp(0, __builtin_bit_cast(int, x), 0x112, 0xf, 0xf, true); break;
                 case 4: v = __builtin_amdgcn_update_dpp(0, __builtin_bit_cast(int, x), 0x114, 0xf, 0xf, true); break; default: v = __builtin_amdgcn_update_dpp(0, __builtin_bit_cast(int, x), 0x118, 0xf, 0xf, true); break; }
    return __builtin_bit_cast(float, v); }
DI float dpp_shr1(float x, int n) { int v; const int one = 0x3f800000;
    switch (n) { case 1: v = __builtin_amdgcn_update_dpp(one, __builtin_bit_cast(int, x), 0x111, 0xf, 0xf, false); break; case 2: v = __builtin_amdgcn_update_dpp(one, __builtin_bit_cast(int, x), 0x112, 0xf, 0xf, false); break;
                 case 4: v = __builtin_amdgcn_update_dpp(one, __builtin_bit_cast(int, x), 0x114, 0xf, 0xf, false); break; default: v = __builtin_amdgcn_update_dpp(one, __builtin_bit_cast(int, x), 0x118, 0xf, 0xf, false); break; }
    return __builtin_bit_cast(float, v); }
struct RwkvP {
    const bf16* PR; const float* mu; const float* muv;
    const float *dbase, *ibase, *vbase, *ksk, *ksa, *brk, *gng, *gnb;
    const bf16 *dupT, *iupT, *vupT, *gupT;
    const bf16* ZROW; bf16 *VF, *VV; float* BON; float* GC; bf16 *W1S, *REFF, *BM; v4u* REC; float* YPRE; bf16* MIX; int layer0;
};
DI const f32x4* vec4p(const float*) { return nullptr; }
DI const LAS f32x4* vec4p(const LAS float*) { return nullptr; }
template <class MP> DI void lerp8(const bf16* crow_, const bf16* prow_, int col, MP mu, float (&z)[8]) {
    const v4u cur = *(const v4u*)(crow_ + col); const v4u prv = *(const v4u*)(prow_ + col);
    const f32x4 m0 = *(decltype(vec4p(mu)))(mu), m1 = *(decltype(vec4p(mu)))(mu + 4);
#pragma unroll
    for (int j = 0; j < 4; ++j) { const float a = bflo(cur[j]), b = bfhi(cur[j]), pa = bflo(prv[j]), pb = bfhi(prv[j]); const float ma = j < 2 ? m0[2 * j] : m1[2 * j - 4], mb = j < 2 ? m0[2 * j + 1] : m1[2 * j - 3];
        z[2 * j] = a + (pa - a) * ma; z[2 * j + 1] = b + (pb - b) * mb; }
}
template <class MP> DI f32x4 lerp4(const bf16* crow_, const bf16* prow_, int col, MP mu) {
    const v2u cur = *(const v2u*)(crow_ + col); const v2u prv = *(const v2u*)(prow_ + col);
    const f32x4 m = *(decltype(vec4p(mu)))(mu);
    f32x4 z; z[0] = bflo(cur.x) + (bflo(prv.x) - bflo(cur.x)) * m[0]; z[1] = bfhi(cur.x) + (bfhi(prv.x) - bfhi(cur.x)) * m[1];
    z[2] = bflo(cur.y) + (bflo(prv.y) - bflo(cur.y)) * m[2]; z[3] = bfhi(cur.y) + (bfhi(prv.y) - bfhi(cur.y)) * m[3]; return z;
}
DI void img_write(LAS unsigned char* img, const f32x4 (&x)[4], int fr, int fq) {
#pragma unroll
    for (int mb = 0; mb < 4; ++mb)
#pragma unroll
        for (int reg = 0; reg < 4; ++reg) *(LAS bf16*)(img + (16 * mb + 4 * fq + reg) * 32 + fr * 2) = (bf16)pk2z(x[mb][reg]);
}
DI bf16x8 lds4z(const LAS unsigned char* p) { const v2u t = *(const LAS v2u*)p; v4u w; w.x = t.x; w.y = t.y; w.z = 0u; w.w = 0u; return __builtin_bit_cast(bf16x8, w); }
constexpr int HC_DUP = 0, HC_IUP = 9216, HC_VUP = 18432, HC_F = 23552, HC_BYTES = 23552 + 736 * 4;
enum { HF_MUR = 0, HF_MUK = 64, HF_MUV = 128, HF_MUW = 192, HF_MUA = 256, HF_MUVR = 320, HF_DB = 352, HF_IB = 416, HF_VB = 480, HF_SK = 544, HF_SA = 608, HF_BR = 672 };
DI void head_cache_fill(const RwkvP& P, int h, LAS unsigned char* hc, int tid) {
    { const int row = tid >> 3, ch = tid & 7;
      *(LAS v4u*)(hc + HC_DUP + row * 144 + ch * 16) = *(const v4u*)(P.dupT + (size_t)(h * 64 + row) * 64 + ch * 8);
      *(LAS v4u*)(hc + HC_IUP + row * 144 + ch * 16) = *(const v4u*)(P.iupT + (size_t)(h * 64 + row) * 64 + ch * 8); }
    if (tid < 256 && !P.layer0) { const int row = tid >> 2, ch = tid & 3; *(LAS v4u*)(hc + HC_VUP + row * 80 + ch * 16) = *(const v4u*)(P.vupT + (size_t)(h * 64 + row) * 32 + ch * 8); }
    LAS float* f = (LAS float*)(hc + HC_F);
    if (tid < 64) { const int c = h * 64 + tid; f[HF_MUR + tid] = P.mu[c]; f[HF_MUK + tid] = P.mu[512 + c]; f[HF_MUV + tid] = P.mu[1024 + c]; f[HF_MUW + tid] = P.mu[1536 + tid]; f[HF_MUA + tid] = P.mu[1600 + tid];
        f[HF_DB + tid] = P.dbase[c]; f[HF_IB + tid] = P.ibase[c]; f[HF_VB + tid] = P.layer0 ? 0.f : P.vbase[c]; f[HF_SK + tid] = P.ksk[c]; f[HF_SA + tid] = P.ksa[c]; f[HF_BR + tid] = P.brk[c];
        if (tid < 32) f[HF_MUVR + tid] = P.layer0 ? 0.f : P.muv[tid]; }
}
DI void rwkv_b1_unit(const RwkvP& P, int unit, LAS unsigned char* wl, const LAS unsigned char* hc, int lane) {
    asm volatile("" : "+v"(lane));
    const int fr = lane & 15, fq = lane >> 4;
    const int seq = unit >> 9, c = unit & 511, b = seq >> 3, h = seq & 7;
    const size_t row = (size_t)b * TSEQ + 16 * c + fr;
    const bool hasprev = (c | fr) != 0;
    const bf16* crp = P.PR + row * PRP; const bf16* prp = hasprev ? crp - PRP : P.ZROW;
    const f32x4 z4 = {0.f, 0.f, 0.f, 0.f};
    const LAS float* hf = (const LAS float*)(hc + HC_F);
    bf16x8 tw[2], al[2], vl;
#pragma unroll
    for (int ks = 0; ks < 2; ++ks) { float z[8]; lerp8(crp, prp, 1536 + 8 * fq + 32 * ks, hf + HF_MUW + 8 * fq + 32 * ks, z);
        tw[ks] = pk8(ftanh(z[0]), ftanh(z[1]), ftanh(z[2]), ftanh(z[3]), ftanh(z[4]), ftanh(z[5]), ftanh(z[6]), ftanh(z[7]));
        lerp8(crp, prp, 1600 + 8 * fq + 32 * ks, hf + HF_MUA + 8 * fq + 32 * ks, z); al[ks] = pk8(z[0], z[1], z[2], z[3], z[4], z[5], z[6], z[7]); }
    if (!P.layer0) { float z[8]; lerp8(crp, prp, 1792 + 8 * fq, hf + HF_MUVR + 8 * fq, z); vl = pk8(z[0], z[1], z[2], z[3], z[4], z[5], z[6], z[7]); }
    f32x4 zr[4], k2[4], kk[4], ai[4], ld[4];
    float nrm = 0.f, bon = 0.f;
#pragma unroll
    for (int mb = 0; mb < 4; ++mb) { const int ch = h * 64 + 16 * mb + 4 * fq; const int n = h * 64 + 16 * mb + fr;
        f32x4 dw = z4, da = z4, dv = z4;
        dw = mfma16(*(const LAS bf16x8*)(hc + HC_DUP + (16 * mb + fr) * 144 + 16 * fq), tw[0], dw); dw = mfma16(*(const LAS bf16x8*)(hc + HC_DUP + (16 * mb + fr) * 144 + 16 * fq + 64), tw[1], dw);
        da = mfma16(*(const LAS bf16x8*)(hc + HC_IUP + (16 * mb + fr) * 144 + 16 * fq), al[0], da); da = mfma16(*(const LAS bf16x8*)(hc + HC_IUP + (16 * mb + fr) * 144 + 16 * fq + 64), al[1], da);
        if (!P.layer0) dv = mfma16(*(const LAS bf16x8*)(hc + HC_VUP + (16 * mb + fr) * 80 + 16 * fq), vl, z4);
        const int cl = 16 * mb + 4 * fq;
        zr[mb] = lerp4(crp, prp, ch, hf + HF_MUR + cl);
        const f32x4 zk = lerp4(crp, prp, 512 + ch, hf + HF_MUK + cl);
        f32x4 zv = lerp4(crp, prp, 1024 + ch, hf + HF_MUV + cl);
        const f32x4 db = *(const LAS f32x4*)(hf + HF_DB + cl), ib = *(const LAS f32x4*)(hf + HF_IB + cl), sk = *(const LAS f32x4*)(hf + HF_SK + cl), sa = *(const LAS f32x4*)(hf + HF_SA + cl), br = *(const LAS f32x4*)(hf + HF_BR + cl);
        if (P.layer0) { v2u w; w.x = pk2(zv[0], zv[1]); w.y = pk2(zv[2], zv[3]); *(v2u*)(P.VF + row * 512 + ch) = w; }
        else { const v2u f = *(const v2u*)(P.VF + row * 512 + ch); const f32x4 vb = *(const LAS f32x4*)(hf + HF_VB + cl); const f32x4 vf = {bflo(f.x), bfhi(f.x), bflo(f.y), bfhi(f.y)};
#pragma unroll
            for (int e = 0; e < 4; ++e) zv[e] = zv[e] + (vf[e] - zv[e]) * fsigmoid(vb[e] + dv[e]); }
        { v2u w; w.x = pk2(zv[0], zv[1]); w.y = pk2(zv[2], zv[3]); *(v2u*)(P.VV + row * 512 + ch) = w; }
#pragma unroll
        for (int reg = 0; reg < 4; ++reg) *(LAS bf16*)(wl + 2 * B1_IMG + (16 * mb + 4 * fq + reg) * 32 + fr * 2) = (bf16)pk2z(zv[reg]);
#pragma unroll
        for (int e = 0; e < 4; ++e) {
            ld[mb][e] = fexp(-0.60653065971f * fsigmoid(db[e] + dw[e]));
            const float a = fsigmoid(ib[e] + da[e]); ai[mb][e] = a;
            const float kr = zk[e] * sk[e]; kk[mb][e] = kr; nrm += kr * kr;
            const float kx = zk[e] * (1.f + (a - 1.f) * sa[e]); k2[mb][e] = kx; bon += zr[mb][e] * kx * br[e]; }
        asm volatile("" ::: "memory");
    }
    nrm += __shfl_xor(nrm, 16); nrm += __shfl_xor(nrm, 32); bon += __shfl_xor(bon, 16); bon += __shfl_xor(bon, 32);
    if (fq == 0) P.BON[row * 8 + h] = bon;
    const float kinv = 1.0f / fmaxf(sqrtf(nrm), 1e-12f);
    f32x4 rt[4], kh[4];
    bf16x8 pa[2], pb[2], pk[2], pr[2];
#pragma unroll
    for (int ks = 0; ks < 2; ++ks) {
        f32x4 at2[2], bt2[2], kt2[2];
#pragma unroll
        for (int m2 = 0; m2 < 2; ++m2) { const int mb = 2 * ks + m2;
            f32x4 gcv, bhv;
#pragma unroll
            for (int e = 0; e < 4; ++e) {
                float gm = ld[mb][e]; gm *= dpp_shr1(gm, 1); gm *= dpp_shr1(gm, 2); gm *= dpp_shr1(gm, 4); gm *= dpp_shr1(gm, 8);
                const float gc = __shfl(gm, lane | 15), gp = dpp_shr1(gm, 1), gi = __builtin_amdgcn_rcpf(gm), ec = gc * gi;
                const float kn = kk[mb][e] * kinv, bb = kn * ai[mb][e];
                at2[m2][e] = -kn * gp; bt2[m2][e] = bb * gi; kt2[m2][e] = k2[mb][e] * gi; rt[mb][e] = zr[mb][e] * gm;
                bhv[e] = bb * ec; kh[mb][e] = k2[mb][e] * ec; gcv[e] = gc; }
            if (fr == 0) *(f32x4*)(P.GC + (size_t)unit * 64 + 16 * mb + 4 * fq) = gcv;
#pragma unroll
            for (int reg = 0; reg < 4; ++reg) { const int o = (16 * mb + 4 * fq + reg) * 32 + fr * 2;
                *(LAS bf16*)(wl + 0 * B1_IMG + o) = (bf16)pk2z(at2[m2][reg]); *(LAS bf16*)(wl + 1 * B1_IMG + o) = (bf16)pk2z(bhv[reg]); }
        }
        pa[ks] = pk8v(at2[0], at2[1]); pb[ks] = pk8v(bt2[0], bt2[1]); pk[ks] = pk8v(kt2[0], kt2[1]); pr[ks] = pk8v(rt[2 * ks], rt[2 * ks + 1]);
    }
    const f32x4 z4b = {0.f, 0.f, 0.f, 0.f};
    f32x4 Aab = mfma16(pb[1], pa[1], mfma16(pb[0], pa[0], z4b));
    f32x4 AakT = mfma16(pa[1], pk[1], mfma16(pa[0], pk[0], z4b));
    f32x4 Arb = mfma16(pb[1], pr[1], mfma16(pb[0], pr[0], z4b));
    f32x4 Ark = mfma16(pk[1], pr[1], mfma16(pk[0], pr[0], z4b));
#pragma unroll
    for (int e = 0; e < 4; ++e) { const int rr = 4 * fq + e; Aab[e] = rr < fr ? Aab[e] : 0.f; AakT[e] = fr < rr ? AakT[e] : 0.f; Arb[e] = rr <= fr ? Arb[e] : 0.f; Ark[e] = rr <= fr ? Ark[e] : 0.f; }
    LAS float* As = (LAS float*)(wl + 5 * B1_IMG);
#pragma unroll
    for (int e = 0; e < 4; ++e) As[(4 * fq + e) * 16 + fr] = Aab[e];
    LDS_WAIT();
    float x[16];
#pragma unroll
    for (int s = 15; s >= 0; --s) { float acc = (s == fr) ? 1.f : 0.f;
        const f32x4 r0 = *(const LAS f32x4*)(As + s * 16), r1 = *(const LAS f32x4*)(As + s * 16 + 4), r2 = *(const LAS f32x4*)(As + s * 16 + 8), r3 = *(const LAS f32x4*)(As + s * 16 + 12);
        const float rowv[16] = {r0[0], r0[1], r0[2], r0[3], r1[0], r1[1], r1[2], r1[3], r2[0], r2[1], r2[2], r2[3], r3[0], r3[1], r3[2], r3[3]};
#pragma unroll
        for (int uu = s + 1; uu < 16; ++uu) acc += rowv[uu] * x[uu];
        x[s] = acc; if ((s & 1) == 0) asm volatile("" ::: "memory"); }
    f32x4 xs;
#pragma unroll
    for (int e = 0; e < 4; ++e) xs[e] = fq == 0 ? x[e] : fq == 1 ? x[4 + e] : fq == 2 ? x[8 + e] : x[12 + e];
    const bf16x8 Tsel = pk4z(xs);
    f32x4 W1[4];
#pragma unroll
    for (int mb = 0; mb < 4; ++mb) W1[mb] = mfma16(lds4z(wl + 0 * B1_IMG + (16 * mb + fr) * 32 + 8 * fq), Tsel, z4);
    const f32x4 GT = mfma16(Tsel, pk4z(AakT), z4);
    img_write(wl + 3 * B1_IMG, W1, fr, fq);
    f32x4 M1T[4];
    const bf16x8 GTp = pk4z(GT);
#pragma unroll
    for (int mb = 0; mb < 4; ++mb) M1T[mb] = mfma16(lds4z(wl + 1 * B1_IMG + (16 * mb + fr) * 32 + 8 * fq), GTp, kh[mb]);
    img_write(wl + 4 * B1_IMG, M1T, fr, fq);
    LDS_WAIT();
    const bf16x8 Arbp = pk4z(Arb);
    f32x4 RE[4];
#pragma unroll
    for (int mb = 0; mb < 4; ++mb) RE[mb] = mfma16(lds4z(wl + 3 * B1_IMG + (16 * mb + fr) * 32 + 8 * fq), Arbp, rt[mb]);
    const f32x4 M2 = mfma16(GTp, Arbp, Ark);
    {   bf16* w1s = P.W1S + ((size_t)unit * 16 + fr) * 64; bf16* re = P.REFF + ((size_t)unit * 16 + fr) * 64;
#pragma unroll
        for (int mb = 0; mb < 4; ++mb) { const int sg = (mb >> 1) * 32 + fq * 8 + (mb & 1) * 4;
            v2u w; w.x = pk2(W1[mb][0], W1[mb][1]); w.y = pk2(W1[mb][2], W1[mb][3]); *(v2u*)(w1s + sg) = w;
            w.x = pk2(RE[mb][0], RE[mb][1]); w.y = pk2(RE[mb][2], RE[mb][3]); *(v2u*)(re + sg) = w; }
        const v2u m2p = {pk2(M2[0], M2[1]), pk2(M2[2], M2[3])};
#pragma unroll
        for (int mb = 0; mb < 4; ++mb) {
            const v2u bq = *(const LAS v2u*)(wl + 1 * B1_IMG + (16 * mb + fr) * 32 + 8 * fq), mq = *(const LAS v2u*)(wl + 4 * B1_IMG + (16 * mb + fr) * 32 + 8 * fq);
            *(v4u*)(P.BM + (((size_t)unit * 64 + 16 * mb + fr) * 4 + fq) * 8) = (v4u){bq.x, bq.y, mq.x, mq.y};
            const v2u vq = *(const LAS v2u*)(wl + 2 * B1_IMG + (16 * mb + fr) * 32 + 8 * fq);
            P.REC[((size_t)unit * 4 + mb) * 64 + lane] = (v4u){vq.x, vq.y, m2p.x, m2p.y}; }
    }
    LDS_WAIT();
}
constexpr int NSEG = 16, SEGCH = NCH / NSEG;
struct ChainIn { bf16x8 w1[2], re[2], bm[4]; v4u rec; f32x4 gc[4]; };
template <int MODE> DI void chain_load(ChainIn& c, const RwkvP& P, int unit, int rb, int lane) {
    const int fr = lane & 15, fq = lane >> 4;
    const bf16* w1s = P.W1S + ((size_t)unit * 16 + fr) * 64 + fq * 8;
    c.w1[0] = ld8(w1s); c.w1[1] = ld8(w1s + 32);
    if (MODE == 2) { const bf16* re = P.REFF + ((size_t)unit * 16 + fr) * 64 + fq * 8; c.re[0] = ld8(re); c.re[1] = ld8(re + 32); }
#pragma unroll
    for (int mb = 0; mb < 4; ++mb) { c.bm[mb] = ld8(P.BM + (((size_t)unit * 64 + 16 * mb + fr) * 4 + fq) * 8); c.gc[mb] = *(const f32x4*)(P.GC + (size_t)unit * 64 + 16 * mb + 4 * fq); }
    if (MODE != 1) c.rec = P.REC[((size_t)unit * 4 + rb) * 64 + lane];
}
template <int MODE> DI void chain_step(f32x4 (&S)[4], const ChainIn& c, float* ypre  ) {
    const f32x4 z4 = {0.f, 0.f, 0.f, 0.f};
    const bf16x8 b0 = pk8v(S[0], S[1]), b1 = pk8v(S[2], S[3]);
    f32x4 ut = mfma16(c.w1[1], b1, mfma16(c.w1[0], b0, z4));
    if (MODE == 2) {
        v4u vlo; vlo.x = c.rec.x; vlo.y = c.rec.y; vlo.z = 0u; vlo.w = 0u;
        v4u m2a; m2a.x = c.rec.z; m2a.y = c.rec.w; m2a.z = 0u; m2a.w = 0u;
        f32x4 y = mfma16(__builtin_bit_cast(bf16x8, m2a), __builtin_bit_cast(bf16x8, vlo), z4);
        y = mfma16(c.re[0], b0, y); y = mfma16(c.re[1], b1, y);
#pragma unroll
        for (int e = 0; e < 4; ++e) ypre[(size_t)e * 512] = y[e];
    }
    v4u uv; uv.x = pk2(ut[0], ut[1]); uv.y = pk2(ut[2], ut[3]); uv.z = MODE == 1 ? 0u : c.rec.x; uv.w = MODE == 1 ? 0u : c.rec.y;
    const bf16x8 ub = __builtin_bit_cast(bf16x8, uv);
#pragma unroll
    for (int mb = 0; mb < 4; ++mb) S[mb] = mfma16(c.bm[mb], ub, S[mb] * c.gc[mb]);
}
template <int MODE> DI void chain_run(f32x4 (&S)[4], const RwkvP& P, int unit0, int nsteps  , int rb, float* yp, int lane) {
    ChainIn c0, c1, c2;
    chain_load<MODE>(c0, P, unit0, rb, lane); chain_load<MODE>(c1, P, unit0 + 1, rb, lane);
    int c = 0;
    for (; c + 3 <= nsteps; c += 3) {
        chain_load<MODE>(c2, P, unit0 + c + 2, rb, lane);
        chain_step<MODE>(S, c0, yp + (size_t)c * 16 * 512);
        if (c + 3 < nsteps) chain_load<MODE>(c0, P, unit0 + c + 3, rb, lane);
        chain_step<MODE>(S, c1, yp + (size_t)(c + 1) * 16 * 512);
        if (c + 4 < nsteps) chain_load<MODE>(c1, P, unit0 + c + 4, rb, lane);
        chain_step<MODE>(S, c2, yp + (size_t)(c + 2) * 16 * 512);
    }
    if (c < nsteps) { chain_step<MODE>(S, c0, yp + (size_t)c * 16 * 512); ++c; }
    if (c < nsteps) { chain_step<MODE>(S, c1, yp + (size_t)c * 16 * 512); ++c; }
}
DI void chain_step_dual(f32x4 (&SQ)[4], f32x4 (&SP)[4], const ChainIn& c) {
    const f32x4 z4 = {0.f, 0.f, 0.f, 0.f};
    const bf16x8 q0 = pk8v(SQ[0], SQ[1]), q1 = pk8v(SQ[2], SQ[3]), p0 = pk8v(SP[0], SP[1]), p1 = pk8v(SP[2], SP[3]);
    const f32x4 utq = mfma16(c.w1[1], q1, mfma16(c.w1[0], q0, z4)), utp = mfma16(c.w1[1], p1, mfma16(c.w1[0], p0, z4));
    v4u uq; uq.x = pk2(utq[0], utq[1]); uq.y = pk2(utq[2], utq[3]); uq.z = c.rec.x; uq.w = c.rec.y;
    v4u up; up.x = pk2(utp[0], utp[1]); up.y = pk2(utp[2], utp[3]); up.z = 0u; up.w = 0u;
    const bf16x8 ubq = __builtin_bit_cast(bf16x8, uq), ubp = __builtin_bit_cast(bf16x8, up);
#pragma unroll
    for (int mb = 0; mb < 4; ++mb) { SQ[mb] = mfma16(c.bm[mb], ubq, SQ[mb] * c.gc[mb]); SP[mb] = mfma16(c.bm[mb], ubp, SP[mb] * c.gc[mb]); }
}
DI void chain_pass1(const RwkvP& P, float* QSEG, float* PSEGT, int seq, int g, int rb, int lane) {
    const int fr = lane & 15, fq = lane >> 4;
    f32x4 SQ[4], SP[4];
#pragma unroll
    for (int mb = 0; mb < 4; ++mb)
#pragma unroll
        for (int e = 0; e < 4; ++e) { SQ[mb][e] = 0.f; SP[mb][e] = ((16 * mb + 4 * fq + e) == (16 * rb + fr)) ? 1.f : 0.f; }
    const int unit0 = seq * NCH + g * SEGCH;
    {   ChainIn c0, c1, c2;
        chain_load<0>(c0, P, unit0, rb, lane); chain_load<0>(c1, P, unit0 + 1, rb, lane);
        int c = 0;
        for (; c + 3 <= SEGCH; c += 3) {
            chain_load<0>(c2, P, unit0 + c + 2, rb, lane);
            chain_step_dual(SQ, SP, c0);
            if (c + 3 < SEGCH) chain_load<0>(c0, P, unit0 + c + 3, rb, lane);
            chain_step_dual(SQ, SP, c1);
            if (c + 4 < SEGCH) chain_load<0>(c1, P, unit0 + c + 4, rb, lane);
            chain_step_dual(SQ, SP, c2);
        }
        if (c < SEGCH) { chain_step_dual(SQ, SP, c0); ++c; }
        if (c < SEGCH) { chain_step_dual(SQ, SP, c1); ++c; }
    }
    const size_t sb = ((size_t)seq * NSEG + g) * 4096;
#pragma unroll
    for (int mb = 0; mb < 4; ++mb) *(f32x4*)(QSEG + sb + (size_t)(16 * rb + fr) * 64 + 16 * mb + 4 * fq) = SQ[mb];
#pragma unroll
    for (int mb = 0; mb < 4; ++mb)
#pragma unroll
        for (int e = 0; e < 4; ++e) PSEGT[sb + (size_t)(16 * mb + 4 * fq + e) * 64 + 16 * rb + fr] = SP[mb][e];
}
DI void split_hl(const f32x4 a, const f32x4 b, bf16x8& hi, bf16x8& lo) {
    f32x4 ah, bh;
#pragma unroll
    for (int e = 0; e < 4; ++e) { ah[e] = rbf(a[e]); bh[e] = rbf(b[e]); }
    hi = pk8v(ah, bh); lo = pk8v(a - ah, b - bh);
}
DI void chain_pass23(const RwkvP& P, const float* QSEG, const float* PSEGT, int seq, int g, int rb, float* wkv_out, int lane) {
    const int fr = lane & 15, fq = lane >> 4, b = seq >> 3, h = seq & 7;
    f32x4 S[4]; for (int mb = 0; mb < 4; ++mb) S[mb] = (f32x4){0.f, 0.f, 0.f, 0.f};
    f32x4 pc[4][2][2], pn[4][2][2];
#define P2_LOAD(PD_, GP_) do { const size_t sb_ = ((size_t)seq * NSEG + (GP_)) * 4096; _Pragma("unroll") for (int mb = 0; mb < 4; ++mb) { \
        _Pragma("unroll") for (int ks = 0; ks < 2; ++ks) { const float* pr_ = PSEGT + sb_ + (size_t)(16 * mb + fr) * 64 + 32 * ks + 4 * fq; PD_[mb][ks][0] = *(const f32x4*)pr_; PD_[mb][ks][1] = *(const f32x4*)(pr_ + 16); } } } while (0)
    if (g > 0) P2_LOAD(pc, 0);
    for (int gp = 0; gp < g; ++gp) {
        f32x4 qc[4];
        { const size_t sb_ = ((size_t)seq * NSEG + gp) * 4096;
#pragma unroll
          for (int mb = 0; mb < 4; ++mb) qc[mb] = *(const f32x4*)(QSEG + sb_ + (size_t)(16 * rb + fr) * 64 + 16 * mb + 4 * fq); }
        if (gp + 1 < g) P2_LOAD(pn, gp + 1);
        bf16x8 bh[2], bl[2]; split_hl(S[0], S[1], bh[0], bl[0]); split_hl(S[2], S[3], bh[1], bl[1]);
#pragma unroll
        for (int mb = 0; mb < 4; ++mb) { f32x4 acc = {0.f, 0.f, 0.f, 0.f};
#pragma unroll
            for (int ks = 0; ks < 2; ++ks) { bf16x8 ah, al; split_hl(pc[mb][ks][0], pc[mb][ks][1], ah, al);
                acc = mfma16(ah, bh[ks], acc); acc = mfma16(al, bh[ks], acc); acc = mfma16(ah, bl[ks], acc); }
            S[mb] = acc + qc[mb]; }
#pragma unroll
        for (int mb = 0; mb < 4; ++mb) {
#pragma unroll
            for (int ks = 0; ks < 2; ++ks) { pc[mb][ks][0] = pn[mb][ks][0]; pc[mb][ks][1] = pn[mb][ks][1]; } }
    }
#undef P2_LOAD
    float* yp = P.YPRE + ((size_t)b * TSEQ + (size_t)g * SEGCH * 16 + 4 * fq) * 512 + h * 64 + 16 * rb + fr;
    chain_run<2>(S, P, seq * NCH + g * SEGCH, SEGCH, rb, yp, lane);
    if (g == NSEG - 1) {
#pragma unroll
        for (int mb = 0; mb < 4; ++mb) *(f32x4*)(wkv_out + (size_t)(16 * rb + fr) * 64 + 16 * mb + 4 * fq) = S[mb];
    }
}
constexpr int GC_GUP = 0, GC_F = 64 * 272, GC_BYTES = 64 * 272 + 256 * 4;
DI void gate_cache_fill(const RwkvP& P, int h, LAS unsigned char* gc, int tid) {
#pragma unroll
    for (int q = 0; q < 2; ++q) { const int idx = tid + 512 * q, row = idx >> 4, ch = idx & 15;
        *(LAS v4u*)(gc + GC_GUP + row * 272 + ch * 16) = *(const v4u*)(P.gupT + (size_t)(h * 64 + row) * 128 + ch * 8); }
    LAS float* f = (LAS float*)(gc + GC_F);
    if (tid < 64) { f[tid] = P.gng[h * 64 + tid]; f[64 + tid] = P.gnb[h * 64 + tid]; }
    if (tid >= 64 && tid < 192) f[128 + tid - 64] = P.mu[1664 + tid - 64];
}
DI void rwkv_b3_unit(const RwkvP& P, int unit, const LAS unsigned char* gc, int lane) {
    asm volatile("" : "+v"(lane));
    const int fr = lane & 15, fq = lane >> 4;
    const int seq = unit >> 9, c = unit & 511, b = seq >> 3, h = seq & 7;
    const size_t row = (size_t)b * TSEQ + 16 * c + fr;
    const bool hasprev = (c | fr) != 0;
    const bf16* crp = P.PR + row * PRP; const bf16* prp = hasprev ? crp - PRP : P.ZROW;
    const f32x4 z4 = {0.f, 0.f, 0.f, 0.f};
    const LAS float* gf = (const LAS float*)(gc + GC_F);
    bf16x8 sg[4];
#pragma unroll
    for (int ks = 0; ks < 4; ++ks) { float z[8]; lerp8(crp, prp, 1664 + 8 * fq + 32 * ks, gf + 128 + 8 * fq + 32 * ks, z);
        sg[ks] = pk8(fsigmoid(z[0]), fsigmoid(z[1]), fsigmoid(z[2]), fsigmoid(z[3]), fsigmoid(z[4]), fsigmoid(z[5]), fsigmoid(z[6]), fsigmoid(z[7])); }
    f32x4 g[4], y[4]; float s = 0.f;
#pragma unroll
    for (int mb = 0; mb < 4; ++mb) { f32x4 a = z4;
#pragma unroll
        for (int ks = 0; ks < 4; ++ks) a = mfma16(*(const LAS bf16x8*)(gc + GC_GUP + (16 * mb + fr) * 272 + 16 * fq + 64 * ks), sg[ks], a);
        g[mb] = a;
        y[mb] = *(const f32x4*)(P.YPRE + row * 512 + h * 64 + 16 * mb + 4 * fq); s += (y[mb][0] + y[mb][1]) + (y[mb][2] + y[mb][3]); }
    s += __shfl_xor(s, 16); s += __shfl_xor(s, 32);
    const float mean = s * (1.f / 64.f); float q = 0.f;
#pragma unroll
    for (int mb = 0; mb < 4; ++mb) { y[mb] = y[mb] - mean; q += (y[mb][0] * y[mb][0] + y[mb][1] * y[mb][1]) + (y[mb][2] * y[mb][2] + y[mb][3] * y[mb][3]); }
    q += __shfl_xor(q, 16); q += __shfl_xor(q, 32);
    const float rstd = 1.0f / sqrtf(q * (1.f / 64.f) + GN_EPS);
    const float bon = P.BON[row * 8 + h];
#pragma unroll
    for (int mb = 0; mb < 4; ++mb) { const int cl = 16 * mb + 4 * fq, ch = h * 64 + cl;
        const f32x4 gg = *(const LAS f32x4*)(gf + cl), gb = *(const LAS f32x4*)(gf + 64 + cl); const v2u vw = *(const v2u*)(P.VV + row * 512 + ch);
        const f32x4 v = {bflo(vw.x), bfhi(vw.x), bflo(vw.y), bfhi(vw.y)};
        const f32x4 o = (y[mb] * rstd * gg + gb + v * bon) * g[mb];
        v2u w; w.x = pk2(o[0], o[1]); w.y = pk2(o[2], o[3]); *(v2u*)(P.MIX + row * 1024 + 512 + ch) = w; }
}
DI f32x16 dec_gemm(const bf16* A, const bf16* Wt, int K, LAS float* red  , int wave, int lane) {
    const int r = lane & 31, h = lane >> 5, kw = K >> 3;
    const bf16* ap = A + (size_t)r * K + wave * kw + 8 * h; const bf16* bp = Wt + (size_t)r * K + wave * kw + 8 * h;
    f32x16 acc; for (int i = 0; i < 16; ++i) acc[i] = 0.f;
#pragma unroll 16
    for (int k = 0; k < kw; k += 16) acc = mfma32(ld8(ap + k), ld8(bp + k), acc);
    __syncthreads();
#pragma unroll
    for (int i = 0; i < 16; ++i) red[(wave * 16 + i) * 64 + lane] = acc[i];
    __syncthreads();
    if (wave == 0) {
#pragma unroll
        for (int i = 0; i < 16; ++i) { float s = 0.f;
#pragma unroll
            for (int w = 0; w < 8; ++w) s += red[(w * 16 + i) * 64 + lane];
            asm volatile("" : "+v"(s) :: "memory"); acc[i] = s; } }
    return acc;
}
DI void dec_row_stats(const float* st, LAS float* sc, int lane) {
    if (lane < 32) { float s = 0.f, q = 0.f; const f32x4* p = (const f32x4*)(st + (size_t)lane * 64);
#pragma unroll
        for (int i = 0; i < 16; ++i) { const f32x4 v = p[i]; s += v[0] + v[2]; q += v[1] + v[3]; if ((i & 3) == 3) asm volatile("" : "+v"(s), "+v"(q) :: "memory"); }
        const float mu = s * (1.f / 1024.f), var = fmaxf(q * (1.f / 1024.f) - mu * mu, 0.f); sc[2 * lane] = mu; sc[2 * lane + 1] = 1.0f / sqrtf(var + LN_EPS); }
    LDS_WAIT();
}
struct DecP {
    unsigned char* dec; int l;
    const float* xs;
    const float *c1in, *c2in, *c1up, *c2up, *g1, *b1, *g2p, *b2p;
    const bf16 *win, *winu, *wout, *wup, *wdn;
    float* out;
};
DI void dec_unit_in(const DecP& D, int u, LAS float* red, LAS float* sc, int wave, int lane) {
    const int r32 = lane & 31, hi = lane >> 5;
    if (u < 105) {
        const int n = 32 * u + r32; const bool fold = D.l > 0;
        const f32x16 acc = dec_gemm((const bf16*)(D.dec + DEC_XB2), D.win + (size_t)(32 * u) * DM, DM, red, wave, lane);
        if (wave != 0) return;
        if (fold) dec_row_stats((const float*)(D.dec + DEC_ST2), sc, lane);
        const float c1 = fold ? D.c1in[n] : 0.f, c2 = fold ? D.c2in[n] : 0.f; const int on = n < 1024 ? swap45(n) : n;
        float* PD = (float*)(D.dec + DEC_PD);
#pragma unroll
        for (int i = 0; i < 16; ++i) { const int row = crow(i, hi); float mu = 0.f, rs = 1.f; if (fold) { mu = sc[2 * row]; rs = sc[2 * row + 1]; } PD[(size_t)row * NIN + on] = (acc[i] - mu * c1) * rs + c2; }
    } else {
        const int v = u - 105, n = 32 * v + r32;
        const f32x16 acc = dec_gemm((const bf16*)(D.dec + DEC_SHB) + (size_t)D.l * MD * DM, D.winu + (size_t)(32 * v) * DM, DM, red, wave, lane);
        if (wave != 0) return;
        float* PS = (float*)(D.dec + DEC_PS);
#pragma unroll
        for (int i = 0; i < 16; ++i) PS[(size_t)crow(i, hi) * NRWU + n] = acc[i];
    }
    LDS_WAIT();
}
DI void dec_unit_res(const bf16* A, const bf16* Wt, int K, int u, bool raw, const float* src, const float* sstat, const float* g, const float* b, float* T, bf16* XB, float* ostat, float* shiftout, LAS float* red, LAS float* sc, int wave, int lane) {
    const int r32 = lane & 31, hi = lane >> 5, n = 32 * u + r32;
    const f32x16 acc = dec_gemm(A, Wt + (size_t)(32 * u) * K, K, red, wave, lane);
    if (wave != 0) return;
    if (!raw) dec_row_stats(sstat, sc, lane);
    const float gg = raw ? 1.f : g[n], bb = raw ? 0.f : b[n];
#pragma unroll
    for (int i = 0; i < 16; ++i) { const int row = crow(i, hi); float mu = 0.f, rs = 1.f; if (!raw) { mu = sc[2 * row]; rs = sc[2 * row + 1]; }
        const float x = (src[(size_t)row * DM + n] - mu) * rs * gg + bb; const float t = ALPHA * x + acc[i];
        T[(size_t)row * DM + n] = t; XB[(size_t)row * DM + n] = (bf16)f2bf(t); if (shiftout) shiftout[(size_t)row * DM + n] = x;
        float s = t, q = t * t;
#pragma unroll
        for (int o = 1; o < 32; o <<= 1) { s += __shfl_xor(s, o); q += __shfl_xor(q, o); }
        if (r32 == 0) { ostat[((size_t)row * 32 + u) * 2] = s; ostat[((size_t)row * 32 + u) * 2 + 1] = q; } }
    LDS_WAIT();
}
DI void dec_unit_up(const DecP& D, int u, LAS float* red, LAS float* sc, int wave, int lane) {
    const int r32 = lane & 31, hi = lane >> 5, n = 32 * u + r32;
    const f32x16 acc = dec_gemm((const bf16*)(D.dec + DEC_XB1), D.wup + (size_t)(32 * u) * DM, DM, red, wave, lane);
    if (wave != 0) return;
    dec_row_stats((const float*)(D.dec + DEC_ST1), sc, lane);
    const float c1 = D.c1up[n], c2 = D.c2up[n]; bf16* HB = (bf16*)(D.dec + DEC_HB);
#pragma unroll
    for (int i = 0; i < 16; ++i) { const int row = crow(i, hi); const float v = fmaxf((acc[i] - sc[2 * row] * c1) * sc[2 * row + 1] + c2, 0.f); HB[(size_t)row * FFD + n] = (bf16)f2bf(v * v); }
    LDS_WAIT();
}
DI void dec_attn_task(const DecP& D, const float* ck, const float* cv, const float* rope, int bd, int h, int p, int lane) {
    const int g = lane >> 4, dq = lane & 15, dd = 1 << (2 * p);
    const float* PD = (const float*)(D.dec + DEC_PD) + (size_t)bd * NIN;
    const f32x4 rr0 = *(const f32x4*)(rope + ((size_t)8192 * 32 + ((4 * dq) & 31)) * 2), rr1 = *(const f32x4*)(rope + ((size_t)8192 * 32 + ((4 * dq) & 31)) * 2 + 4);
    const f32x4 cs = {rr0[0], rr0[2], rr1[0], rr1[2]}, sn = {rr0[1], rr0[3], rr1[1], rr1[3]};
    const float sgn = dq < 8 ? -1.f : 1.f;
    f32x4 q = *(const f32x4*)(PD + h * 64 + 4 * dq), kn = *(const f32x4*)(PD + 512 + h * 64 + 4 * dq); const f32x4 vn = *(const f32x4*)(PD + 1024 + h * 64 + 4 * dq);
    { f32x4 qp, kp;
#pragma unroll
      for (int e = 0; e < 4; ++e) { qp[e] = __shfl_xor(q[e], 8); kp[e] = __shfl_xor(kn[e], 8); }
      q = q * cs + qp * sn * sgn; kn = kn * cs + kp * sn * sgn; }
    if (p == 0 && g == 0) { *(f32x4*)(D.out + O_KS + ((size_t)D.l * MD + bd) * 512 + h * 64 + 4 * dq) = kn; *(f32x4*)(D.out + O_VS + ((size_t)D.l * MD + bd) * 512 + h * 64 + 4 * dq) = vn; }
    float s0 = (q[0] * kn[0] + q[1] * kn[1]) + (q[2] * kn[2] + q[3] * kn[3]);
#pragma unroll
    for (int o = 1; o < 16; o <<= 1) s0 += __shfl_xor(s0, o);
    s0 *= 0.125f;
    const size_t cbase = (((size_t)D.l * MD + bd) * 2048) * 512 + h * 64 + 4 * dq;
    float mx = -INFINITY, den = 0.f; f32x4 o4 = {0.f, 0.f, 0.f, 0.f};
#pragma unroll 8
    for (int it = 0; it < 32; ++it) { const int j = 1 + 4 * it + g; const size_t off = cbase + (size_t)(2048 - j * dd) * 512;
        const f32x4 kr = *(const f32x4*)(ck + off); const f32x4 vr = *(const f32x4*)(cv + off);
        float s = (q[0] * kr[0] + q[1] * kr[1]) + (q[2] * kr[2] + q[3] * kr[3]);
#pragma unroll
        for (int o = 1; o < 16; o <<= 1) s += __shfl_xor(s, o);
        s *= 0.125f;
        const float mn = fmaxf(mx, s), sc = fexp(mx - mn), pj = fexp(s - mn);
        den = den * sc + pj; o4 = o4 * sc + vr * pj; mx = mn; }
    float mg = fmaxf(mx, __shfl_xor(mx, 16)); mg = fmaxf(mg, __shfl_xor(mg, 32)); mg = fmaxf(mg, s0);
    { const float sc = fexp(mx - mg); den *= sc; o4 = o4 * sc; }
    den += __shfl_xor(den, 16); den += __shfl_xor(den, 32);
#pragma unroll
    for (int e = 0; e < 4; ++e) { o4[e] += __shfl_xor(o4[e], 16); o4[e] += __shfl_xor(o4[e], 32); }
    const float p0 = fexp(s0 - mg); den += p0; o4 = (o4 + vn * p0) * (1.0f / den); mx = mg;
    if (g == 0) *(f32x4*)((float*)(D.dec + DEC_OP) + ((size_t)p * MD + bd) * 512 + h * 64 + 4 * dq) = o4;
    if (lane == 0) ((float*)(D.dec + DEC_LSE))[((size_t)p * MD + bd) * 8 + h] = mx + __logf(den);
}
DI void dec_rwkv_task(const DecP& D, const float* const* in, int bd, int h, LAS float* sv  , int lane) {
    const int l = D.l, ch = h * 64 + lane;
    const float* PD = (const float*)(D.dec + DEC_PD) + (size_t)bd * NIN + RW0; const float* PS = (const float*)(D.dec + DEC_PS) + (size_t)bd * NRWU;
    const float* mu = in[8] + (size_t)l * 1792;
    auto zf = [&](int col) { const float pr = PD[col], pv = PS[col]; return pr + (pv - pr) * mu[col]; };
    const float zr = zf(ch), zk = zf(512 + ch), zv0 = zf(1024 + ch);
    float vl = 0.f; if (l > 0 && lane < 32) { const float pr = PD[1792 + lane], pv = PS[1792 + lane]; vl = pr + (pv - pr) * in[9][(size_t)(l - 1) * 32 + lane]; }
    sv[lane] = ftanh(zf(1536 + lane)); sv[64 + lane] = zf(1600 + lane); sv[128 + lane] = fsigmoid(zf(1664 + lane)); sv[192 + lane] = fsigmoid(zf(1728 + lane)); sv[256 + lane] = vl;
    LDS_WAIT();
    float dw = 0.f, da = 0.f, dv = 0.f, gt = 0.f;
    const float* du = in[11] + (size_t)l * 64 * 512 + ch; const float* iu = in[13] + (size_t)l * 64 * 512 + ch; const float* gu = in[14] + (size_t)l * 128 * 512 + ch;
#pragma unroll 2
    for (int m4 = 0; m4 < 16; ++m4) { const f32x4 a = *(const LAS f32x4*)(sv + 4 * m4), b = *(const LAS f32x4*)(sv + 64 + 4 * m4), c = *(const LAS f32x4*)(sv + 128 + 4 * m4), d = *(const LAS f32x4*)(sv + 192 + 4 * m4);
#pragma unroll
        for (int e = 0; e < 4; ++e) { const int m = 4 * m4 + e; dw += a[e] * du[(size_t)m * 512]; da += b[e] * iu[(size_t)m * 512]; gt += c[e] * gu[(size_t)m * 512] + d[e] * gu[(size_t)(64 + m) * 512]; } }
    if (l > 0) { const float* vu = in[16] + (size_t)(l - 1) * 32 * 512 + ch;
#pragma unroll
        for (int m4 = 0; m4 < 8; ++m4) { const f32x4 a = *(const LAS f32x4*)(sv + 256 + 4 * m4);
#pragma unroll
            for (int e = 0; e < 4; ++e) dv += a[e] * vu[(size_t)(4 * m4 + e) * 512]; } }
    const float w = -fsoftplus(-(in[10][(size_t)l * 512 + ch] + dw)) - 0.5f, decay = fexp(-fexp(w));
    const float a = fsigmoid(in[12][(size_t)l * 512 + ch] + da);
    float* VFD = (float*)(D.dec + DEC_VF) + (size_t)bd * 512 + ch;
    float v = zv0; if (l == 0) *VFD = zv0; else v = zv0 + (*VFD - zv0) * fsigmoid(in[15][(size_t)(l - 1) * 512 + ch] + dv);
    const float kr = zk * in[17][(size_t)l * 512 + ch]; const float kn = kr / fmaxf(sqrtf(wave_sum(kr * kr)), 1e-12f);
    const float k2 = zk * (1.f + (a - 1.f) * in[18][(size_t)l * 512 + ch]);
    const float bon = wave_sum(zr * k2 * in[19][(size_t)l * 512 + ch]);
    LDS_WAIT();
    sv[320 + lane] = -kn; sv[384 + lane] = decay; sv[448 + lane] = kn * a; sv[512 + lane] = k2; sv[576 + lane] = zr;
    LDS_WAIT();
    const float* S0 = in[3] + ((((size_t)l * MD + bd) * NH + h) * 64 + lane) * 64;
    float* So = D.out + O_WKS + ((((size_t)l * MD + bd) * NH + h) * 64 + lane) * 64;
    float sa = 0.f;
    { f32x4 Sr[16];
#pragma unroll
      for (int q = 0; q < 16; ++q) Sr[q] = *(const f32x4*)(S0 + 4 * q);
#pragma unroll
      for (int q = 0; q < 16; ++q) { const f32x4 a4 = *(const LAS f32x4*)(sv + 320 + 4 * q); sa += (Sr[q][0] * a4[0] + Sr[q][1] * a4[1]) + (Sr[q][2] * a4[2] + Sr[q][3] * a4[3]); } }
    asm volatile("" ::: "memory");
    float y = 0.f;
#pragma unroll 8
    for (int q = 0; q < 16; ++q) { const f32x4 s0 = *(const f32x4*)(S0 + 4 * q); const f32x4 w4 = *(const LAS f32x4*)(sv + 384 + 4 * q), b4 = *(const LAS f32x4*)(sv + 448 + 4 * q), k4 = *(const LAS f32x4*)(sv + 512 + 4 * q), r4 = *(const LAS f32x4*)(sv + 576 + 4 * q);
        const f32x4 s4 = s0 * w4 + b4 * sa + k4 * v; *(f32x4*)(So + 4 * q) = s4; y += (s4[0] * r4[0] + s4[1] * r4[1]) + (s4[2] * r4[2] + s4[3] * r4[3]); }
    const float mean = wave_sum(y) * (1.f / 64.f), dy = y - mean, var = wave_sum(dy * dy) * (1.f / 64.f);
    const float o = (dy * (1.0f / sqrtf(var + GN_EPS)) * in[20][(size_t)l * 512 + ch] + in[21][(size_t)l * 512 + ch] + bon * v) * gt;
    ((float*)(D.dec + DEC_MIX))[(size_t)bd * DM + 512 + ch] = o;
    LDS_WAIT();
}
DI void dec_finalize_row(const DecP& D, const float* gain, int bd, int lane) {
    const int h = lane >> 3; const float* L = (const float*)(D.dec + DEC_LSE); const float* OPD = (const float*)(D.dec + DEC_OP);
    const float l0 = L[((size_t)0 * MD + bd) * 8 + h], l1 = L[((size_t)1 * MD + bd) * 8 + h], l2 = L[((size_t)2 * MD + bd) * 8 + h];
    const float mx = fmaxf(l0, fmaxf(l1, l2)); float w0 = fexp(l0 - mx), w1 = fexp(l1 - mx), w2 = fexp(l2 - mx); const float inv = 1.0f / (w0 + w1 + w2); w0 *= inv; w1 *= inv; w2 *= inv;
    float v[8]; float ss = 0.f;
#pragma unroll
    for (int e = 0; e < 8; ++e) { v[e] = w0 * OPD[((size_t)0 * MD + bd) * 512 + lane * 8 + e] + w1 * OPD[((size_t)1 * MD + bd) * 512 + lane * 8 + e] + w2 * OPD[((size_t)2 * MD + bd) * 512 + lane * 8 + e]; ss += v[e] * v[e]; }
    ss = wave_sum(ss); const float rinv = 1.0f / sqrtf(ss * (1.f / 512.f) + RMS_EPS);
    bf16* MB = (bf16*)(D.dec + DEC_MIXB) + (size_t)bd * DM; const float* MX = (const float*)(D.dec + DEC_MIX) + (size_t)bd * DM + 512;
#pragma unroll
    for (int e = 0; e < 8; ++e) { MB[lane * 8 + e] = (bf16)f2bf(v[e] * rinv * gain[lane * 8 + e]); MB[512 + lane * 8 + e] = (bf16)f2bf(MX[lane * 8 + e]); }
}
#ifndef PH_MASK
#define PH_MASK 0x1ff
#endif
#define PH_ON(k) ((PH_MASK >> (k)) & 1)
#ifndef PH_DUP
#define PH_DUP 0
#endif
#define PH_REP(k) for (int rep_ = 0; rep_ < (((PH_DUP >> (k)) & 1) ? 2 : 1); ++rep_)
DI unsigned lds_task_next(volatile LAS unsigned* ctr, int lane) {
    unsigned t = 0; if (lane == 0) t = __hip_atomic_fetch_add((LAS unsigned*)ctr, 1u, __ATOMIC_RELAXED, __HIP_MEMORY_SCOPE_WORKGROUP);
    return (unsigned)__builtin_amdgcn_readfirstlane((int)t);
}
DI DecP make_dec(unsigned char* ws, const float* const* in, float* out, int l) {
    DecP D; D.dec = ws + WS_DEC; D.l = l; D.xs = in[1];
    D.c1in = (const float*)(ws + WS_C1IN) + l * NIN; D.c2in = (const float*)(ws + WS_C2IN) + l * NIN; D.c1up = (const float*)(ws + WS_C1UP) + l * FFD; D.c2up = (const float*)(ws + WS_C2UP) + l * FFD;
    D.g1 = in[24] + (size_t)l * DM; D.b1 = in[25] + (size_t)l * DM; D.g2p = l > 0 ? in[28] + (size_t)(l - 1) * DM : nullptr; D.b2p = l > 0 ? in[29] + (size_t)(l - 1) * DM : nullptr;
    D.win = (const bf16*)(ws + WS_WIN) + (size_t)l * NIN * DM; D.winu = (const bf16*)(ws + WS_WINU) + (size_t)l * NRWU * DM; D.wout = (const bf16*)(ws + WS_WOUT) + (size_t)l * DM * DM;
    D.wup = (const bf16*)(ws + WS_WUP) + (size_t)l * FFD * DM; D.wdn = (const bf16*)(ws + WS_WDN) + (size_t)l * DM * FFD; D.out = out; return D;
}
DI RwkvP make_rwkv(unsigned char* ws, const float* const* in, int l) {
    RwkvP R; R.PR = (const bf16*)(ws + WS_PR); R.mu = in[8] + (size_t)l * 1792; R.muv = l > 0 ? in[9] + (size_t)(l - 1) * 32 : nullptr;
    R.dbase = in[10] + (size_t)l * 512; R.ibase = in[12] + (size_t)l * 512; R.vbase = l > 0 ? in[15] + (size_t)(l - 1) * 512 : nullptr; R.ksk = in[17] + (size_t)l * 512; R.ksa = in[18] + (size_t)l * 512; R.brk = in[19] + (size_t)l * 512;
    R.gng = in[20] + (size_t)l * 512; R.gnb = in[21] + (size_t)l * 512;
    R.dupT = (const bf16*)(ws + WS_DUPT) + (size_t)l * 512 * 64; R.iupT = (const bf16*)(ws + WS_IUPT) + (size_t)l * 512 * 64; R.vupT = l > 0 ? (const bf16*)(ws + WS_VUPT) + (size_t)(l - 1) * 512 * 32 : nullptr; R.gupT = (const bf16*)(ws + WS_GUPT) + (size_t)l * 512 * 128;
    R.ZROW = (const bf16*)(ws + WS_CTL + 512 * 1024); R.VF = (bf16*)(ws + WS_VF); R.VV = (bf16*)(ws + WS_VV); R.BON = (float*)(ws + WS_BON); R.GC = (float*)(ws + WS_GC); R.W1S = (bf16*)(ws + WS_PT); R.REFF = (bf16*)(ws + WS_REFF); R.BM = (bf16*)(ws + WS_QT); R.REC = (v4u*)(ws + WS_YLOC);
    R.YPRE = (float*)(ws + WS_YPRE); R.MIX = (bf16*)(ws + WS_MIX); R.layer0 = (l == 0); return R;
}
#define PHASE_VARS() int tid_p = (int)threadIdx.x; asm volatile("" : "+v"(tid_p)); const int lane = tid_p & 63; const int wave = __builtin_amdgcn_readfirstlane(tid_p >> 6); \
    unsigned zo_p; asm volatile("s_mov_b32 %0, 0" : "=s"(zo_p)); unsigned char* ws = args.ws + zo_p; const float* const* in = args.in + zo_p; float* out = args.out + zo_p; \
    const int gw = F.vcu * NWAVES + wave; const int rgw = (F.G - 1 - (int)blockIdx.x) * NWAVES + wave; LAS float* dsc = (LAS float*)(L3 + 65536); LAS float* dred = (LAS float*)L3; const int rwg = F.G - 1 - (int)blockIdx.x; (void)gw; (void)rgw; (void)dsc; (void)dred; (void)rwg; (void)lane; (void)in; (void)out
__global__ void __launch_bounds__(NWAVES * 64, 2) mega_fwd(Args args) {
    extern __shared__ __attribute__((aligned(16))) unsigned char lds[];
    Frame F;
    F.lds = lds; F.MISC = (volatile LAS unsigned*)((LAS unsigned char*)lds + MISC_OFF);
    F.tid = threadIdx.x; F.lane = F.tid & 63; F.wave = __builtin_amdgcn_readfirstlane(F.tid >> 6);
    F.G = gridDim.x; { const int bx = blockIdx.x; F.vcu = (F.G % 8 == 0) ? (bx % 8) * (F.G / 8) + bx / 8 : bx; }
    F.gw = F.vcu * NWAVES + F.wave; F.NGW = F.G * NWAVES;
    F.in = args.in; F.out = args.out; F.ws = args.ws; F.ctl = (gu32*)(args.ws + WS_CTL);
    LAS unsigned char* L3 = (LAS unsigned char*)lds;
    for (int u = F.tid; u < (LDS_BYTES - RING_BYTES) / 4; u += NWAVES * 64) ((LAS unsigned*)(L3 + RING_BYTES))[u] = 0u;
    __syncthreads();
    XcdBarrier bar = xcd_barrier_post((unsigned*)(F.ctl + CW_BAR), F.MISC + 8);
#define GRID_BAR() do { XcdBarrier b2_ = bar; asm volatile("" : "+s"(b2_.x)); xcd_barrier(b2_); } while (0)

    PH_REP(0) { if (PH_ON(0)) p0_prologue(F);
    GRID_BAR(); }

    for (int l = 0; l < DEPTH; ++l) {
        PH_REP(1) {
        if (PH_ON(1))
        {   PHASE_VARS(); const DecP D = make_dec(ws, in, out, l);
            pg8::Gemm g{(const pg8::bf16_t*)(ws + WS_XB2), (const pg8::bf16_t*)D.win, M, NIN, DM}; pg8::StaticOrder S; S.init(M, NIN, F.G, (int)blockIdx.x);
            pg8::EpiIn E{ws, out, l};
            pg8::gemm_phase<pg8::EpiIn, pg8::StaticOrder, true, true>((PG8_LAS unsigned char*)L3, g, S, E, tid_p);
            for (int u = rwg; u < 162; u += F.G) dec_unit_in(D, u, dred, dsc, wave, lane);
        }
        GRID_BAR();
        }

#define ATT_QUEUE() do { LAS unsigned char* wl_ = L3 + wave * 10240; const int bh_ = F.vcu >> 4, span_ = F.vcu & 15; \
        for (;;) { const unsigned t_ = lds_task_next(F.MISC, lane); if (t_ >= 48u) break; \
            if (t_ >= 48u) { const int dt_ = (int)blockIdx.x * 4 + (int)(t_ - 48u); \
                if (dt_ < 768) dec_attn_task(D, in[4], in[5], (const float*)(ws + WS_ROPE), dt_ / 24, (dt_ % 24) / 3, dt_ % 3, lane); \
                else dec_rwkv_task(D, in, (dt_ - 768) >> 3, (dt_ - 768) & 7, (LAS float*)wl_, lane); continue; } \
            const int p_ = (int)t_ >> 4, idx_ = (int)t_ & 15; \
            const int cls_ = p_ == 0 ? 0 : p_ == 1 ? (idx_ >> 2) : idx_, qblk_ = p_ == 0 ? span_ * 16 + idx_ : p_ == 1 ? span_ * 4 + (idx_ & 3) : span_; \
            attn_task((const bf16*)(ws + WS_QB), (const bf16*)(ws + WS_KB), (const bf16*)(ws + WS_VB), (bf16*)(ws + WS_OP), (float*)(ws + WS_LSE), bh_ >> 3, bh_ & 7, p_, cls_, qblk_, wl_, lane); } } while (0)
        PH_REP(3) {
        if (PH_ON(3))
        {   PHASE_VARS(); const DecP D = make_dec(ws, in, out, l); const RwkvP R = make_rwkv(ws, in, l);
            if (tid_p == 0) F.MISC[0] = 0u;
            if (l == 0) colsum_finish(ws, gw * 64 + lane, F.NGW * 64);
            { LAS unsigned char* wl1 = L3 + wave * 12288; LAS unsigned char* hc = L3 + 8 * 12288;
              head_cache_fill(R, (F.vcu >> 4) & 7, hc, tid_p);
              __syncthreads();
#pragma unroll 1
              for (int i = 0; i < 4; ++i) rwkv_b1_unit(R, F.vcu * 32 + wave + 8 * i, wl1, hc, lane); }
            VM_WAIT(); __syncthreads();
            if (wave >= 4) { const int dt = (int)blockIdx.x * 4 + (wave - 4);
                if (dt < 768) dec_attn_task(D, in[4], in[5], (const float*)(ws + WS_ROPE), dt / 24, (dt % 24) / 3, dt % 3, lane);
                else dec_rwkv_task(D, in, (dt - 768) >> 3, (dt - 768) & 7, (LAS float*)(L3 + wave * 10240), lane); }
            if (wave < 4) chain_pass1(R, (float*)(ws + WS_SEGQ), (float*)(ws + WS_SEGP), F.vcu >> 4, F.vcu & 15, wave, lane);
            ATT_QUEUE();
            if ((PH_DUP >> 12) & 1) { __syncthreads(); if (tid_p == 0) F.MISC[0] = 0u; __syncthreads(); ATT_QUEUE(); }
        }
        GRID_BAR();
        }
        PH_REP(9) {
        if (PH_ON(3))
        {   PHASE_VARS(); const DecP D = make_dec(ws, in, out, l); const RwkvP R = make_rwkv(ws, in, l);
            const int seq = F.vcu >> 4, sg = F.vcu & 15;
            LAS unsigned char* gcache = L3 + 98304; gate_cache_fill(R, seq & 7, gcache, tid_p);
            if (wave < 4) chain_pass23(R, (const float*)(ws + WS_SEGQ), (const float*)(ws + WS_SEGP), seq, sg, wave, out + O_WKP + ((size_t)l * 16 + seq) * 4096, lane);
            else { for (int i = 0; i < 16; ++i) attn_finalize_row((const bf16*)(ws + WS_OP), (const float*)(ws + WS_LSE), in[22] + (size_t)l * 512, (bf16*)(ws + WS_MIX), (int)blockIdx.x * 64 + (wave - 4) * 16 + i, lane);
                if (blockIdx.x < MD && wave == 4) dec_finalize_row(D, in[22] + (size_t)l * 512, (int)blockIdx.x, lane); }
            VM_WAIT(); __syncthreads();
#pragma unroll 1
            for (int i = 0; i < 4; ++i) rwkv_b3_unit(R, seq * NCH + sg * SEGCH + wave + 8 * i, gcache, lane);
        }
        GRID_BAR();
        }

        PH_REP(5) {
        if (PH_ON(5))
        {   PHASE_VARS(); const DecP D = make_dec(ws, in, out, l);
            pg8::Gemm g{(const pg8::bf16_t*)(ws + WS_MIX), (const pg8::bf16_t*)D.wout, M, DM, DM}; pg8::StaticOrder S; S.init(M, DM, F.G, (int)blockIdx.x);
            pg8::EpiRes<false> E{ws, in, out, l};
            pg8::gemm_phase<pg8::EpiRes<false>, pg8::StaticOrder, false, true>((PG8_LAS unsigned char*)L3, g, S, E, tid_p);
            for (int u = rwg; u < 32; u += F.G)
                dec_unit_res((const bf16*)(D.dec + DEC_MIXB), D.wout, DM, u, l == 0, l == 0 ? D.xs : (const float*)(D.dec + DEC_T2), (const float*)(D.dec + DEC_ST2), D.g2p, D.b2p, (float*)(D.dec + DEC_T1), (bf16*)(D.dec + DEC_XB1), (float*)(D.dec + DEC_ST1),
                             out + O_SHS + (size_t)l * MD * DM, dred, dsc, wave, lane);
        }
        GRID_BAR();
        }

        PH_REP(6) {
        if (PH_ON(6))
        {   PHASE_VARS(); const DecP D = make_dec(ws, in, out, l);
            pg8::Gemm g{(const pg8::bf16_t*)(ws + WS_XB1), (const pg8::bf16_t*)D.wup, M, FFD, DM}; pg8::StaticOrder S; S.init(M, FFD, F.G, (int)blockIdx.x);
            pg8::EpiUp E{ws, l};
            pg8::gemm_phase<pg8::EpiUp, pg8::StaticOrder, true, true>((PG8_LAS unsigned char*)L3, g, S, E, tid_p);
            for (int u = rwg; u < 128; u += F.G) dec_unit_up(D, u, dred, dsc, wave, lane);
        }
        GRID_BAR();
        }

        PH_REP(7) {
        if (PH_ON(7))
        {   PHASE_VARS(); const DecP D = make_dec(ws, in, out, l);
            pg8::Gemm g{(const pg8::bf16_t*)(ws + WS_H), (const pg8::bf16_t*)D.wdn, M, DM, FFD}; pg8::StaticOrder S; S.init(M, DM, F.G, (int)blockIdx.x);
            pg8::EpiRes<true> E{ws, in, out, l};
            PH_REP(11) { pg8::gemm_phase<pg8::EpiRes<true>, pg8::StaticOrder, false, true>((PG8_LAS unsigned char*)L3, g, S, E, tid_p); }
            PH_REP(10) for (int u = rwg; u < 32; u += F.G)
                dec_unit_res((const bf16*)(D.dec + DEC_HB), D.wdn, FFD, u, false, (const float*)(D.dec + DEC_T1), (const float*)(D.dec + DEC_ST1), D.g1, D.b1, (float*)(D.dec + DEC_T2), (bf16*)(D.dec + DEC_XB2), (float*)(D.dec + DEC_ST2), nullptr, dred, dsc, wave, lane);
        }
        GRID_BAR();
        }
    }
    if (PH_ON(8))
    {   PHASE_VARS(); const float* g = in[28] + (size_t)3 * DM; const float* b = in[29] + (size_t)3 * DM;
        for (int r = gw; r < M; r += F.NGW) { float mu, rs; pg8::row_stats((const float*)(ws + WS_STAT2), r, mu, rs);
            const v2u* t = (const v2u*)((const bf16*)(ws + WS_XB2) + (size_t)r * DM) + lane; f32x4* o = (f32x4*)(out + O_Y + (size_t)r * DM) + lane;
#pragma unroll
            for (int j = 0; j < 4; ++j) { const f32x4 gg = *((const f32x4*)g + lane + 64 * j), bb = *((const f32x4*)b + lane + 64 * j); const v2u w = t[64 * j]; const f32x4 tv = {bflo(w.x), bfhi(w.x), bflo(w.y), bfhi(w.y)}; o[64 * j] = (tv - mu) * rs * gg + bb; } }
        if (rgw < MD) { LAS float* fsc = dsc + wave * 64; dec_row_stats((const float*)(ws + WS_DEC + DEC_ST2), fsc, lane); const float mu = fsc[2 * rgw], rs = fsc[2 * rgw + 1];
            const f32x4* t = (const f32x4*)((const float*)(ws + WS_DEC + DEC_T2) + (size_t)rgw * DM) + lane; f32x4* o = (f32x4*)(out + O_YS + (size_t)rgw * DM) + lane;
#pragma unroll
            for (int j = 0; j < 4; ++j) { const f32x4 gg = *((const f32x4*)g + lane + 64 * j), bb = *((const f32x4*)b + lane + 64 * j); o[64 * j] = (t[64 * j] - mu) * rs * gg + bb; } }
    }
}

extern "C" void kernel_launch(void* const* d_in, const int* in_sizes, int n_in, void* d_out, int out_size, void* d_ws, size_t ws_size, hipStream_t stream) {
    static int grid = 0;
    if (grid == 0) {
        if (n_in != 30 || out_size != (int)O_END || ws_size < WS_END) { fprintf(stderr, "kernel_launch: unexpected problem (n_in %d, out %d, ws %zu); nothing launched\n", n_in, out_size, ws_size); grid = -1; return; }
        int dev = 0, cus = 0, per_cu = 0;
        if (hipGetDevice(&dev) != hipSuccess || hipDeviceGetAttribute(&cus, hipDeviceAttributeMultiprocessorCount, dev) != hipSuccess) { fprintf(stderr, "kernel_launch: device query failed\n"); grid = -1; return; }
        if (hipFuncSetAttribute((const void*)mega_fwd, hipFuncAttributeMaxDynamicSharedMemorySize, LDS_BYTES) != hipSuccess) { fprintf(stderr, "kernel_launch: hipFuncSetAttribute failed\n"); grid = -1; return; }
        if (hipOccupancyMaxActiveBlocksPerMultiprocessor(&per_cu, (const void*)mega_fwd, NWAVES * 64, LDS_BYTES) != hipSuccess || per_cu < 1) fprintf(stderr, "kernel_launch: occupancy query reports %d\n", per_cu);
        (void)hipGetLastError();
        if (cus < 256) { fprintf(stderr, "kernel_launch: needs 256 CUs (found %d)\n", cus); grid = -1; return; }
        grid = 256;
    }
    if (grid < 0) return;
    if (hipMemsetAsync((char*)d_ws + WS_CTL, 0, CTL_ZERO_BYTES, stream) != hipSuccess) { fprintf(stderr, "kernel_launch: memset failed\n"); return; }
    Args a{};
    for (int i = 0; i < 30; ++i) a.in[i] = (const float*)d_in[i];
    a.out = (float*)d_out; a.ws = (unsigned char*)d_ws;
    hipLaunchKernelGGL(mega_fwd, dim3(grid), dim3(NWAVES * 64), LDS_BYTES, stream, a);
    const hipError_t le = hipPeekAtLastError();
    if (le != hipSuccess) fprintf(stderr, "kernel_launch: launch failed: %s\n", hipGetErrorName(le));
}
```

Baseline: 3.422 ms.

## Permute GEMM output columns and stage tiles in LDS for wide coalesced accesses

Turns on the permuted column layout (PERM) in the input and residual GEMM epilogues so each lane owns 8 contiguous columns, which allows 16-byte stores to the bf16 buffers in place of 8-byte ones. The weight transpose uses a matching new column permutation. Attention now loads K and V as whole rows, 8 lanes per row, stages them through LDS, and writes its output through LDS as coalesced 16-byte rows. The RWKV token-shift inputs come from LDS tiles, and the W1S/REFF/PSEGT layouts are rearranged so loads vectorise. This trades extra LDS round-trips and barriers for fewer, wider global transactions, and depends on the permutation staying consistent across every producer and consumer.

```diff
diff --git a/kernel.hip b/kernel.hip
--- a/kernel.hip
+++ b/kernel.hip
@@ -43,14 +43,14 @@
 typedef float f32x2e __attribute__((ext_vector_type(2)));
 typedef unsigned u32x2e __attribute__((ext_vector_type(2)));
 struct EpiIn {
-    static constexpr bool PERM = false, AFTER_DRAIN = false;
+    static constexpr bool PERM = true, AFTER_DRAIN = false;
     unsigned char* ws; float* out; int l;
     __device__ __forceinline__ void operator()(const f32x4 (&acc)[2][2][4][2], const Unit& u, int wr, int wc, int fr, int fq) const {
         asm volatile("" ::: "memory"); __builtin_amdgcn_sched_barrier(0);
         const int fold = l > 0; const float* stat = (const float*)(ws + WSO_STAT2); const float* c1 = (const float*)(ws + WSO_C1IN) + l * 3584; const float* c2 = (const float*)(ws + WSO_C2IN) + l * 3584;
         bf16_t* QB = (bf16_t*)(ws + WSO_QB); bf16_t* KB = (bf16_t*)(ws + WSO_KB); bf16_t* VB = (bf16_t*)(ws + WSO_VB); bf16_t* PR = (bf16_t*)(ws + WSO_PR); const float* rope = (const float*)(ws + WSO_ROPE);
         float* outk = out + OO_KP + (size_t)l * 2 * 2048 * 512; float* outv = out + OO_VP + (size_t)l * 2 * 2048 * 512; const float qscale = 0.125f * 1.4426950408889634f;
-        const int cb = u.pn * BM + wc * 32 + 4 * fq;
+        const int cb = u.pn * BM + wc * 32 + 8 * fq;
         const int i0 = 16 * (wc & 1) + 4 * fq; const bool roped = u.pn < 4;
         const int rbase = u.pm * BM + wr * 64 + fr;
         float mu8[8], rs8[8];
@@ -60,7 +60,7 @@
         for (int bj = 0; bj < 2; ++bj) {
             f32x4 c1v[2], c2v[2];
 #pragma unroll
-            for (int n = 0; n < 2; ++n) { c1v[n] = fold ? *(const f32x4*)(c1 + cb + bj * HALF + n * 16) : (f32x4){0.f, 0.f, 0.f, 0.f}; c2v[n] = fold ? *(const f32x4*)(c2 + cb + bj * HALF + n * 16) : (f32x4){0.f, 0.f, 0.f, 0.f}; }
+            for (int n = 0; n < 2; ++n) { c1v[n] = fold ? *(const f32x4*)(c1 + cb + bj * HALF + n * 4) : (f32x4){0.f, 0.f, 0.f, 0.f}; c2v[n] = fold ? *(const f32x4*)(c2 + cb + bj * HALF + n * 4) : (f32x4){0.f, 0.f, 0.f, 0.f}; }
 #pragma unroll
             for (int gq = 0; gq < 8; ++gq) {
                 const int ai = gq >> 2, m = gq & 3;
@@ -87,21 +87,19 @@
                         if (pos >= 6144) { float* ok = outk + ((size_t)(b * 2048 + pos - 6144)) * 512 + head * 64 + i0; *(f32x4*)ok = y1; *(f32x4*)(ok + 32) = y2; }
                     }
                 } else if (u.pn < 6) {
-#pragma unroll
-                    for (int n = 0; n < 2; ++n) { const int c = cb + bj * HALF + n * 16 - 1024; const f32x4 x = v[n];
-                        u32x2e w; w.x = cvt_pk_bf16(x[0], x[1]); w.y = cvt_pk_bf16(x[2], x[3]); *(u32x2e*)(VB + (size_t)r * 512 + c) = w;
-                        if (pos >= 6144) *(f32x4*)(outv + ((size_t)(b * 2048 + pos - 6144)) * 512 + c) = x; }
+                    const int c = cb + bj * HALF - 1024;
+                    u32x4 w; w.x = cvt_pk_bf16(v[0][0], v[0][1]); w.y = cvt_pk_bf16(v[0][2], v[0][3]); w.z = cvt_pk_bf16(v[1][0], v[1][1]); w.w = cvt_pk_bf16(v[1][2], v[1][3]); *(u32x4*)(VB + (size_t)r * 512 + c) = w;
+                    if (pos >= 6144) { float* ov = outv + ((size_t)(b * 2048 + pos - 6144)) * 512 + c; *(f32x4*)ov = v[0]; *(f32x4*)(ov + 4) = v[1]; }
                 } else {
-#pragma unroll
-                    for (int n = 0; n < 2; ++n) { const int c = cb + bj * HALF + n * 16 - 1536; const f32x4 x = v[n];
-                        if (c < 1824) { u32x2e w; w.x = cvt_pk_bf16(x[0], x[1]); w.y = cvt_pk_bf16(x[2], x[3]); *(u32x2e*)(PR + (size_t)r * 2048 + c) = w; } }
+                    const int c = cb + bj * HALF - 1536;
+                    if (c < 1824) { u32x4 w; w.x = cvt_pk_bf16(v[0][0], v[0][1]); w.y = cvt_pk_bf16(v[0][2], v[0][3]); w.z = cvt_pk_bf16(v[1][0], v[1][1]); w.w = cvt_pk_bf16(v[1][2], v[1][3]); *(u32x4*)(PR + (size_t)r * 2048 + c) = w; }
                 }
             }
         }
     }
 };
 template <bool IS_F> struct EpiRes {
-    static constexpr bool PERM = false, AFTER_DRAIN = true;
+    static constexpr bool PERM = true, AFTER_DRAIN = true;
     unsigned char* ws; const float* const* in; float* out; int l;
     __device__ __forceinline__ void fused(f32x4 (&acc)[2][2][4][2], const Unit& u, int wr, int wc, int fr, int fq, PG8_LAS unsigned char* lds, int wid, int lane) const {
         const int raw = (!IS_F && l == 0) ? 1 : 0;
@@ -111,13 +109,11 @@
         bf16_t* XB = (bf16_t*)(ws + (IS_F ? WSO_XB2 : WSO_XB1)); float* ostat = (float*)(ws + (IS_F ? WSO_STAT2 : WSO_STAT1));
         float* shiftout = (IS_F || raw) ? nullptr : out + OO_SHP + (size_t)l * 2 * 1024; const float alpha = 1.6817928305074290f;
         PG8_LAS f32x2e* P = (PG8_LAS f32x2e*)lds;
-        const int cb = u.pn * BM + wc * 32 + 4 * fq;
+        const int cb = u.pn * BM + wc * 32 + 8 * fq;
         const int rbase = u.pm * BM + wr * 64 + fr;
-        u32x2e cur[2][2], nxt[2][2]; f32x4 sa = {0.f, 0.f, 0.f, 0.f}, sb = sa, san = sa, sbn = sa;
-#pragma unroll
-        for (int bj = 0; bj < 2; ++bj)
-#pragma unroll
-            for (int n = 0; n < 2; ++n) { cur[bj][n] = *(const u32x2e*)(src + (size_t)rbase * 1024 + cb + bj * HALF + n * 16); nxt[bj][n] = cur[bj][n]; }
+        u32x4 cur[2], nxt[2]; f32x4 sa = {0.f, 0.f, 0.f, 0.f}, sb = sa, san = sa, sbn = sa;
+#pragma unroll
+        for (int bj = 0; bj < 2; ++bj) { cur[bj] = *(const u32x4*)(src + (size_t)rbase * 1024 + cb + bj * HALF); nxt[bj] = cur[bj]; }
         if (!raw) { sa = *(const f32x4*)(sstat + (size_t)rbase * 8); sb = *(const f32x4*)(sstat + (size_t)rbase * 8 + 4); }
 #pragma unroll
         for (int gq = 0; gq < 8; ++gq) {
@@ -125,32 +121,29 @@
             const int r = rbase + ai * HALF + m * 16;
             if (gq < 7) { const int rn = rbase + ((gq + 1) >> 2) * HALF + ((gq + 1) & 3) * 16;
 #pragma unroll
-                for (int bj = 0; bj < 2; ++bj)
-#pragma unroll
-                    for (int n = 0; n < 2; ++n) nxt[bj][n] = *(const u32x2e*)(src + (size_t)rn * 1024 + cb + bj * HALF + n * 16);
+                for (int bj = 0; bj < 2; ++bj) nxt[bj] = *(const u32x4*)(src + (size_t)rn * 1024 + cb + bj * HALF);
                 if (!raw) { san = *(const f32x4*)(sstat + (size_t)rn * 8); sbn = *(const f32x4*)(sstat + (size_t)rn * 8 + 4); } }
             asm volatile("" ::: "memory");
             float mu = 0.f, rs = 1.f;
             if (!raw) { const float ssum = (sa[0] + sa[2]) + (sb[0] + sb[2]), qsum = (sa[1] + sa[3]) + (sb[1] + sb[3]); mu = ssum * (1.f / 1024.f); rs = 1.0f / sqrtf(fmaxf(qsum * (1.f / 1024.f) - mu * mu, 0.f) + 1e-5f); }
             float s = 0.f, q = 0.f;
 #pragma unroll
-            for (int bj = 0; bj < 2; ++bj)
-#pragma unroll
-                for (int n = 0; n < 2; ++n) { const int c = cb + bj * HALF + n * 16; const size_t off = (size_t)r * 1024 + c;
-                    const f32x4 gvv = raw ? (f32x4){1.f, 1.f, 1.f, 1.f} : *(const f32x4*)(g + c), bvv = raw ? (f32x4){0.f, 0.f, 0.f, 0.f} : *(const f32x4*)(b + c);
-                    const u32x2e cw = cur[bj][n];
-                    const f32x4 cf = {__builtin_bit_cast(float, cw.x << 16), __builtin_bit_cast(float, cw.x & 0xffff0000u), __builtin_bit_cast(float, cw.y << 16), __builtin_bit_cast(float, cw.y & 0xffff0000u)};
+            for (int bj = 0; bj < 2; ++bj) { const int c = cb + bj * HALF; const size_t off = (size_t)r * 1024 + c; const u32x4 cw = cur[bj]; u32x4 wout;
+#pragma unroll
+                for (int n = 0; n < 2; ++n) {
+                    const f32x4 gvv = raw ? (f32x4){1.f, 1.f, 1.f, 1.f} : *(const f32x4*)(g + c + 4 * n), bvv = raw ? (f32x4){0.f, 0.f, 0.f, 0.f} : *(const f32x4*)(b + c + 4 * n);
+                    const unsigned w0 = n ? cw.z : cw.x, w1 = n ? cw.w : cw.y;
+                    const f32x4 cf = {__builtin_bit_cast(float, w0 << 16), __builtin_bit_cast(float, w0 & 0xffff0000u), __builtin_bit_cast(float, w1 << 16), __builtin_bit_cast(float, w1 & 0xffff0000u)};
                     const f32x4 x = (cf - mu) * rs * gvv + bvv;
                     const f32x4 t = x * alpha + acc[ai][bj][m][n];
-                    u32x2e w; w.x = cvt_pk_bf16(t[0], t[1]); w.y = cvt_pk_bf16(t[2], t[3]); *(u32x2e*)(XB + off) = w;
+                    const unsigned p0 = cvt_pk_bf16(t[0], t[1]), p1 = cvt_pk_bf16(t[2], t[3]); if (n) { wout.z = p0; wout.w = p1; } else { wout.x = p0; wout.y = p1; }
                     s += (t[0] + t[1]) + (t[2] + t[3]); q += (t[0] * t[0] + t[1] * t[1]) + (t[2] * t[2] + t[3] * t[3]);
-                    if (shiftout && (r & 8191) == 8191) *(f32x4*)(shiftout + (size_t)(r >> 13) * 1024 + c) = x; }
+                    if (shiftout && (r & 8191) == 8191) *(f32x4*)(shiftout + (size_t)(r >> 13) * 1024 + c + 4 * n) = x; }
+                *(u32x4*)(XB + off) = wout; }
             s += __shfl_xor(s, 16); s += __shfl_xor(s, 32); q += __shfl_xor(q, 16); q += __shfl_xor(q, 32);
             if (fq == 0) P[(ai * HALF + wr * 64 + m * 16 + fr) * 4 + wc] = (f32x2e){s, q};
 #pragma unroll
-            for (int bj = 0; bj < 2; ++bj)
-#pragma unroll
-                for (int n = 0; n < 2; ++n) cur[bj][n] = nxt[bj][n];
+            for (int bj = 0; bj < 2; ++bj) cur[bj] = nxt[bj];
             sa = san; sb = sbn;
         }
         asm volatile("s_waitcnt lgkmcnt(0)" ::: "memory"); __builtin_amdgcn_s_barrier(); asm volatile("" ::: "memory");
@@ -427,7 +420,8 @@
 DI float fsigmoid(float x) { return __builtin_amdgcn_rcpf(1.f + __expf(-x)); }
 DI float ftanh(float x) { return 1.f - 2.f * __builtin_amdgcn_rcpf(__expf(2.f * x) + 1.f); }
 DI float fsoftplus(float x) { return fmaxf(x, 0.f) + __logf(1.f + __expf(-fabsf(x))); }
-DI int swap45(int c) { return (c & ~0x30) | ((c & 0x10) << 1) | ((c & 0x20) >> 1); }
+DI int orig2lgcl(int o) { return (o & ~63) | (((o >> 4) & 1) << 5) | (((o >> 2) & 3) << 3) | (((o >> 5) & 1) << 2) | (o & 3); }
+DI int lgcl2orig(int c) { return (c & ~63) | (((c >> 2) & 1) << 5) | (((c >> 5) & 1) << 4) | (((c >> 3) & 3) << 2) | (c & 3); }
 #define XB_TMO      128
 #define XB_XCNT(j)  (256  + 64 * (j))
 #define XB_XSUB(j)  (1280 + 64 * (j))
@@ -513,13 +507,13 @@
     if (gsc) gk = gsc[k0 + lane]; if (bsh) bk = bsh[k0 + lane];
 #pragma unroll
     for (int i = 0; i < 32; ++i) { const int kk = 2 * i + (lane >> 5); float v = wv[i]; s2 += v * __shfl(bk, kk); v *= __shfl(gk, kk); s1 += rbf(v); scr[kk * 33 + (lane & 31)] = v; }
-    if (csum) { s1 += __shfl_xor(s1, 32); s2 += __shfl_xor(s2, 32); if (lane < 32) { int dr = n0 + lane; if (SWAP) dr = swap45(dr); csum[(size_t)(kb * 2 + 0) * ncs + row_off + dr] = s1; csum[(size_t)(kb * 2 + 1) * ncs + row_off + dr] = s2; } }
+    if (csum) { s1 += __shfl_xor(s1, 32); s2 += __shfl_xor(s2, 32); if (lane < 32) { int dr = n0 + lane; if (SWAP) dr = orig2lgcl(dr); csum[(size_t)(kb * 2 + 0) * ncs + row_off + dr] = s1; csum[(size_t)(kb * 2 + 1) * ncs + row_off + dr] = s2; } }
     LDS_WAIT(); asm volatile("" ::: "memory");
     const int c = lane & 7;
 #pragma unroll
     for (int j = 0; j < 4; ++j) { const int n = (lane >> 3) + 8 * j; const LAS float* s = scr + (8 * c) * 33 + n;
         v4u o; o.x = pk2(s[0 * 33], s[1 * 33]); o.y = pk2(s[2 * 33], s[3 * 33]); o.z = pk2(s[4 * 33], s[5 * 33]); o.w = pk2(s[6 * 33], s[7 * 33]);
-        int dr = n0 + n; if (SWAP) dr = swap45(dr);
+        int dr = n0 + n; if (SWAP) dr = orig2lgcl(dr);
         *(v4u*)(WT + (size_t)(row_off + dr) * K + k0 + 8 * c) = o; }
     LDS_WAIT(); asm volatile("" ::: "memory");
 }
@@ -589,21 +583,28 @@
     for (int d0 = 0; d0 < 4; ++d0) qf[d0] = ld8(QB + qrow * 512 + h * 64 + d0 * 16 + hi * 8);
     f32x16 s[5];
     const int kt0 = (m0 >= 128) ? 0 : (128 - m0) / 32;
-    bf16x8 kf[5][4];
+    const int krow8 = lane >> 3, kch = lane & 7;
+    v4u kr[5][4];
+#pragma unroll
+    for (int kt = 0; kt < 5; ++kt)
+#pragma unroll
+        for (int i_ = 0; i_ < 4; ++i_) { const int mk = m0 - 128 + 32 * kt + 8 * i_ + krow8; const size_t krow = rowb + (size_t)(mk < 0 ? 0 : mk) * dd + cls;
+            kr[kt][i_] = *(const v4u*)(KB + krow * 512 + h * 64 + kch * 8); }
 #pragma unroll
     for (int kt = 0; kt < 5; ++kt) {
-        const int mk = m0 - 128 + 32 * kt + r32;
-        const size_t krow = rowb + (size_t)(mk < 0 ? 0 : mk) * dd + cls;
-#pragma unroll
-        for (int d0 = 0; d0 < 4; ++d0) kf[kt][d0] = ld8(KB + krow * 512 + h * 64 + d0 * 16 + hi * 8);
-    }
-#pragma unroll
-    for (int kt = 0; kt < 5; ++kt) {
+        LAS unsigned char* kb = wl + (kt & 1) * 32 * VPITCH;
+#pragma unroll
+        for (int i_ = 0; i_ < 4; ++i_) *(LAS v4u*)(kb + (8 * i_ + krow8) * VPITCH + kch * 16) = kr[kt][i_];
+        LDS_WAIT();
+        bf16x8 kf[4];
+#pragma unroll
+        for (int d0 = 0; d0 < 4; ++d0) kf[d0] = *(const LAS bf16x8*)(kb + r32 * VPITCH + d0 * 32 + hi * 16);
         f32x16 a; for (int i = 0; i < 16; ++i) a[i] = 0.f;
 #pragma unroll
-        for (int d0 = 0; d0 < 4; ++d0) a = mfma32(kf[kt][d0], qf[d0], a);
+        for (int d0 = 0; d0 < 4; ++d0) a = mfma32(kf[d0], qf[d0], a);
         s[kt] = a;
     }
+    LDS_WAIT();
 #pragma unroll
     for (int kt = 0; kt < 5; ++kt) {
         if (kt < kt0) {
@@ -634,16 +635,17 @@
     const unsigned vb0 = (unsigned)(uintptr_t)wl;
     const int g = lane >> 4, i16 = lane & 15, qq = i16 >> 2, pp = i16 & 3;
     const unsigned traddr = (unsigned)((4 * (g >> 1) + qq) * VPITCH + (16 * (g & 1) + 4 * pp) * 2);
-    const int vkey = lane >> 1, vhalf = lane & 1;
+    const int vrow8 = lane >> 3, vch = lane & 7;
     v4u vr[4];
-#define ATT_LOADV(KT) do { const int mk_ = m0 - 128 + 32 * (KT) + vkey; const size_t vrow_ = rowb + (size_t)mk_ * dd + cls; const v4u* src_ = (const v4u*)(VB + vrow_ * 512 + h * 64 + vhalf * 32); \
-        vr[0] = src_[0]; vr[1] = src_[1]; vr[2] = src_[2]; vr[3] = src_[3]; } while (0)
+#define ATT_LOADV(KT) do { _Pragma("unroll") for (int i_ = 0; i_ < 4; ++i_) { const int mk_ = m0 - 128 + 32 * (KT) + 8 * i_ + vrow8; const size_t vrow_ = rowb + (size_t)mk_ * dd + cls; \
+        vr[i_] = *(const v4u*)(VB + vrow_ * 512 + h * 64 + vch * 8); } } while (0)
     ATT_LOADV(kt0);
 #pragma unroll
     for (int kt = 0; kt < 5; ++kt) {
         if (kt >= kt0) {
             LAS unsigned char* vb = wl + (kt & 1) * 32 * VPITCH;
-            { LAS v4u* dst = (LAS v4u*)(vb + vkey * VPITCH + vhalf * 64); dst[0] = vr[0]; dst[1] = vr[1]; dst[2] = vr[2]; dst[3] = vr[3]; }
+#pragma unroll
+            for (int i_ = 0; i_ < 4; ++i_) *(LAS v4u*)(vb + (8 * i_ + vrow8) * VPITCH + vch * 16) = vr[i_];
             if (kt + 1 < 5) ATT_LOADV(kt + 1);
             LDS_WAIT();
             const unsigned base = vb0 + (unsigned)((kt & 1) * 32 * VPITCH) + traddr;
@@ -661,9 +663,13 @@
     if (hi == 0) { wsf[r32] = __builtin_amdgcn_rcpf(lsum); LSE[((size_t)p * M + qrow) * 8 + h] = mx + __builtin_amdgcn_logf(lsum); }
     LDS_WAIT();
 #pragma unroll
-    for (int i = 0; i < 16; ++i) { const int q = crow(i, hi); const float li = wsf[q]; const size_t orow = rowb + (size_t)(m0 + q) * dd + cls;
-        bf16* op = OP + ((size_t)p * M + orow) * 512 + h * 64 + r32;
-        op[0] = (bf16)pk2z(o[0][i] * li); op[32] = (bf16)pk2z(o[1][i] * li); }
+    for (int i = 0; i < 16; ++i) { const int q = crow(i, hi); const float li = wsf[q];
+        *(LAS bf16*)(wl + q * VPITCH + r32 * 2) = (bf16)pk2z(o[0][i] * li); *(LAS bf16*)(wl + q * VPITCH + 64 + r32 * 2) = (bf16)pk2z(o[1][i] * li); }
+    LDS_WAIT();
+    { const int orow8 = lane >> 3, och = lane & 7;
+#pragma unroll
+      for (int i_ = 0; i_ < 4; ++i_) { const v4u w = *(const LAS v4u*)(wl + (8 * i_ + orow8) * VPITCH + och * 16); const size_t orow = rowb + (size_t)(m0 + 8 * i_ + orow8) * dd + cls;
+          *(v4u*)(OP + ((size_t)p * M + orow) * 512 + h * 64 + och * 8) = w; } }
     LDS_WAIT();
 }
 DI void attn_finalize_row(const bf16* OP, const float* LSE, const float* gain, bf16* MIX, int row, int lane) {
@@ -684,6 +690,9 @@
     *(v4u*)(MIX + (size_t)row * 1024 + lane * 8) = w;
 }
 constexpr int B1_IMG = 2048, B1_WLDS = 5 * B1_IMG + 1024;
+constexpr int IMG_V = 0, IMG_A = 1 * B1_IMG, IMG_B = 2 * B1_IMG, IMG_W = 3 * B1_IMG, IMG_M = 4 * B1_IMG;
+constexpr int TIL = 1 * B1_IMG, TIL_LP = 336, TIL_RP = 144, TIL_RSZ = 17 * TIL_RP;
+static_assert(17 * TIL_LP <= 4 * B1_IMG && 3 * TIL_RSZ <= 4 * B1_IMG, "input tiles fit the image area");
 DI float dpp_shr(float x, int n) { int v;
     switch (n) { case 1: v = __builtin_amdgcn_update_dpp(0, __builtin_bit_cast(int, x), 0x111, 0xf, 0xf, true); break; case 2: v = __builtin_amdgcn_update_dpp(0, __builtin_bit_cast(int, x), 0x112, 0xf, 0xf, true); break;
                  case 4: v = __builtin_amdgcn_update_dpp(0, __builtin_bit_cast(int, x), 0x114, 0xf, 0xf, true); break; default: v = __builtin_amdgcn_update_dpp(0, __builtin_bit_cast(int, x), 0x118, 0xf, 0xf, true); break; }
@@ -713,6 +722,19 @@
     f32x4 z; z[0] = bflo(cur.x) + (bflo(prv.x) - bflo(cur.x)) * m[0]; z[1] = bfhi(cur.x) + (bfhi(prv.x) - bfhi(cur.x)) * m[1];
     z[2] = bflo(cur.y) + (bflo(prv.y) - bflo(cur.y)) * m[2]; z[3] = bfhi(cur.y) + (bfhi(prv.y) - bfhi(cur.y)) * m[3]; return z;
 }
+template <class MP> DI void lerp8l(const LAS unsigned char* crow_, const LAS unsigned char* prow_, int colb, MP mu, float (&z)[8]) {
+    const v4u cur = *(const LAS v4u*)(crow_ + colb); const v4u prv = *(const LAS v4u*)(prow_ + colb);
+    const f32x4 m0 = *(decltype(vec4p(mu)))(mu), m1 = *(decltype(vec4p(mu)))(mu + 4);
+#pragma unroll
+    for (int j = 0; j < 4; ++j) { const float a = bflo(cur[j]), b = bfhi(cur[j]), pa = bflo(prv[j]), pb = bfhi(prv[j]); const float ma = j < 2 ? m0[2 * j] : m1[2 * j - 4], mb = j < 2 ? m0[2 * j + 1] : m1[2 * j - 3];
+        z[2 * j] = a + (pa - a) * ma; z[2 * j + 1] = b + (pb - b) * mb; }
+}
+template <class MP> DI f32x4 lerp4l(const LAS unsigned char* crow_, const LAS unsigned char* prow_, int colb, MP mu) {
+    const v2u cur = *(const LAS v2u*)(crow_ + colb); const v2u prv = *(const LAS v2u*)(prow_ + colb);
+    const f32x4 m = *(decltype(vec4p(mu)))(mu);
+    f32x4 z; z[0] = bflo(cur.x) + (bflo(prv.x) - bflo(cur.x)) * m[0]; z[1] = bfhi(cur.x) + (bfhi(prv.x) - bfhi(cur.x)) * m[1];
+    z[2] = bflo(cur.y) + (bflo(prv.y) - bflo(cur.y)) * m[2]; z[3] = bfhi(cur.y) + (bfhi(prv.y) - bfhi(cur.y)) * m[3]; return z;
+}
 DI void img_write(LAS unsigned char* img, const f32x4 (&x)[4], int fr, int fq) {
 #pragma unroll
     for (int mb = 0; mb < 4; ++mb)
@@ -737,16 +759,38 @@
     const int fr = lane & 15, fq = lane >> 4;
     const int seq = unit >> 9, c = unit & 511, b = seq >> 3, h = seq & 7;
     const size_t row = (size_t)b * TSEQ + 16 * c + fr;
-    const bool hasprev = (c | fr) != 0;
-    const bf16* crp = P.PR + row * PRP; const bf16* prp = hasprev ? crp - PRP : P.ZROW;
     const f32x4 z4 = {0.f, 0.f, 0.f, 0.f};
     const LAS float* hf = (const LAS float*)(hc + HC_F);
+    const bf16* row0p = P.PR + ((size_t)b * TSEQ + 16 * c) * PRP;
+#define TROW(rr) (((rr) == 0 && c == 0) ? P.ZROW : row0p + ((rr) - 1) * PRP)
+    v4u tl[6], tr3[3][3];
+#pragma unroll
+    for (int i = 0; i < 5; ++i) { const int idx = lane + 64 * i; if (idx < 272) { const int rr = idx >> 4, pc = idx & 15; tl[i] = *(const v4u*)(TROW(rr) + 1536 + pc * 8); } }
+    { const int idx = lane; const int rr = idx >> 2, pc = idx & 3; tl[5] = (v4u){0u, 0u, 0u, 0u}; if (!P.layer0) { tl[5] = *(const v4u*)(TROW(rr) + 1792 + pc * 8); } }
+    v4u tl16 = {0u, 0u, 0u, 0u}; if (!P.layer0 && lane < 4) tl16 = *(const v4u*)(TROW(16) + 1792 + lane * 8);
+#pragma unroll
+    for (int ten = 0; ten < 3; ++ten)
+#pragma unroll
+        for (int i = 0; i < 3; ++i) { const int idx = lane + 64 * i; if (idx < 136) { const int rr = idx >> 3, pc = idx & 7; tr3[ten][i] = *(const v4u*)(TROW(rr) + ten * 512 + h * 64 + pc * 8); } }
+#pragma unroll
+    for (int i = 0; i < 5; ++i) { const int idx = lane + 64 * i; if (idx < 272) { const int rr = idx >> 4, pc = idx & 15; *(LAS v4u*)(wl + TIL + rr * TIL_LP + pc * 16) = tl[i]; } }
+    { const int rr = lane >> 2, pc = lane & 3; *(LAS v4u*)(wl + TIL + rr * TIL_LP + 256 + pc * 16) = tl[5]; if (lane < 4) *(LAS v4u*)(wl + TIL + 16 * TIL_LP + 256 + lane * 16) = tl16; }
+    LDS_WAIT();
+    const LAS unsigned char* lcr = wl + TIL + (fr + 1) * TIL_LP; const LAS unsigned char* lpr = wl + TIL + fr * TIL_LP;
     bf16x8 tw[2], al[2], vl;
 #pragma unroll
-    for (int ks = 0; ks < 2; ++ks) { float z[8]; lerp8(crp, prp, 1536 + 8 * fq + 32 * ks, hf + HF_MUW + 8 * fq + 32 * ks, z);
+    for (int ks = 0; ks < 2; ++ks) { float z[8]; lerp8l(lcr, lpr, (8 * fq + 32 * ks) * 2, hf + HF_MUW + 8 * fq + 32 * ks, z);
         tw[ks] = pk8(ftanh(z[0]), ftanh(z[1]), ftanh(z[2]), ftanh(z[3]), ftanh(z[4]), ftanh(z[5]), ftanh(z[6]), ftanh(z[7]));
-        lerp8(crp, prp, 1600 + 8 * fq + 32 * ks, hf + HF_MUA + 8 * fq + 32 * ks, z); al[ks] = pk8(z[0], z[1], z[2], z[3], z[4], z[5], z[6], z[7]); }
-    if (!P.layer0) { float z[8]; lerp8(crp, prp, 1792 + 8 * fq, hf + HF_MUVR + 8 * fq, z); vl = pk8(z[0], z[1], z[2], z[3], z[4], z[5], z[6], z[7]); }
+        lerp8l(lcr, lpr, 128 + (8 * fq + 32 * ks) * 2, hf + HF_MUA + 8 * fq + 32 * ks, z); al[ks] = pk8(z[0], z[1], z[2], z[3], z[4], z[5], z[6], z[7]); }
+    if (!P.layer0) { float z[8]; lerp8l(lcr, lpr, 256 + 8 * fq * 2, hf + HF_MUVR + 8 * fq, z); vl = pk8(z[0], z[1], z[2], z[3], z[4], z[5], z[6], z[7]); }
+    LDS_WAIT();
+#pragma unroll
+    for (int ten = 0; ten < 3; ++ten)
+#pragma unroll
+        for (int i = 0; i < 3; ++i) { const int idx = lane + 64 * i; if (idx < 136) { const int rr = idx >> 3, pc = idx & 7; *(LAS v4u*)(wl + TIL + ten * TIL_RSZ + rr * TIL_RP + pc * 16) = tr3[ten][i]; } }
+    LDS_WAIT();
+#undef TROW
+    const LAS unsigned char* rcr = wl + TIL + (fr + 1) * TIL_RP; const LAS unsigned char* rpr = wl + TIL + fr * TIL_RP;
     f32x4 zr[4], k2[4], kk[4], ai[4], ld[4];
     float nrm = 0.f, bon = 0.f;
 #pragma unroll
@@ -756,9 +800,9 @@
         da = mfma16(*(const LAS bf16x8*)(hc + HC_IUP + (16 * mb + fr) * 144 + 16 * fq), al[0], da); da = mfma16(*(const LAS bf16x8*)(hc + HC_IUP + (16 * mb + fr) * 144 + 16 * fq + 64), al[1], da);
         if (!P.layer0) dv = mfma16(*(const LAS bf16x8*)(hc + HC_VUP + (16 * mb + fr) * 80 + 16 * fq), vl, z4);
         const int cl = 16 * mb + 4 * fq;
-        zr[mb] = lerp4(crp, prp, ch, hf + HF_MUR + cl);
-        const f32x4 zk = lerp4(crp, prp, 512 + ch, hf + HF_MUK + cl);
-        f32x4 zv = lerp4(crp, prp, 1024 + ch, hf + HF_MUV + cl);
+        zr[mb] = lerp4l(rcr, rpr, cl * 2, hf + HF_MUR + cl);
+        const f32x4 zk = lerp4l(rcr + TIL_RSZ, rpr + TIL_RSZ, cl * 2, hf + HF_MUK + cl);
+        f32x4 zv = lerp4l(rcr + 2 * TIL_RSZ, rpr + 2 * TIL_RSZ, cl * 2, hf + HF_MUV + cl);
         const f32x4 db = *(const LAS f32x4*)(hf + HF_DB + cl), ib = *(const LAS f32x4*)(hf + HF_IB + cl), sk = *(const LAS f32x4*)(hf + HF_SK + cl), sa = *(const LAS f32x4*)(hf + HF_SA + cl), br = *(const LAS f32x4*)(hf + HF_BR + cl);
         if (P.layer0) { v2u w; w.x = pk2(zv[0], zv[1]); w.y = pk2(zv[2], zv[3]); *(v2u*)(P.VF + row * 512 + ch) = w; }
         else { const v2u f = *(const v2u*)(P.VF + row * 512 + ch); const f32x4 vb = *(const LAS f32x4*)(hf + HF_VB + cl); const f32x4 vf = {bflo(f.x), bfhi(f.x), bflo(f.y), bfhi(f.y)};
@@ -766,7 +810,7 @@
             for (int e = 0; e < 4; ++e) zv[e] = zv[e] + (vf[e] - zv[e]) * fsigmoid(vb[e] + dv[e]); }
         { v2u w; w.x = pk2(zv[0], zv[1]); w.y = pk2(zv[2], zv[3]); *(v2u*)(P.VV + row * 512 + ch) = w; }
 #pragma unroll
-        for (int reg = 0; reg < 4; ++reg) *(LAS bf16*)(wl + 2 * B1_IMG + (16 * mb + 4 * fq + reg) * 32 + fr * 2) = (bf16)pk2z(zv[reg]);
+        for (int reg = 0; reg < 4; ++reg) *(LAS bf16*)(wl + IMG_V + (16 * mb + 4 * fq + reg) * 32 + fr * 2) = (bf16)pk2z(zv[reg]);
 #pragma unroll
         for (int e = 0; e < 4; ++e) {
             ld[mb][e] = fexp(-0.60653065971f * fsigmoid(db[e] + dw[e]));
@@ -796,7 +840,7 @@
             if (fr == 0) *(f32x4*)(P.GC + (size_t)unit * 64 + 16 * mb + 4 * fq) = gcv;
 #pragma unroll
             for (int reg = 0; reg < 4; ++reg) { const int o = (16 * mb + 4 * fq + reg) * 32 + fr * 2;
-                *(LAS bf16*)(wl + 0 * B1_IMG + o) = (bf16)pk2z(at2[m2][reg]); *(LAS bf16*)(wl + 1 * B1_IMG + o) = (bf16)pk2z(bhv[reg]); }
+                *(LAS bf16*)(wl + IMG_A + o) = (bf16)pk2z(at2[m2][reg]); *(LAS bf16*)(wl + IMG_B + o) = (bf16)pk2z(bhv[reg]); }
         }
         pa[ks] = pk8v(at2[0], at2[1]); pb[ks] = pk8v(bt2[0], bt2[1]); pk[ks] = pk8v(kt2[0], kt2[1]); pr[ks] = pk8v(rt[2 * ks], rt[2 * ks + 1]);
     }
@@ -825,31 +869,31 @@
     const bf16x8 Tsel = pk4z(xs);
     f32x4 W1[4];
 #pragma unroll
-    for (int mb = 0; mb < 4; ++mb) W1[mb] = mfma16(lds4z(wl + 0 * B1_IMG + (16 * mb + fr) * 32 + 8 * fq), Tsel, z4);
+    for (int mb = 0; mb < 4; ++mb) W1[mb] = mfma16(lds4z(wl + IMG_A + (16 * mb + fr) * 32 + 8 * fq), Tsel, z4);
     const f32x4 GT = mfma16(Tsel, pk4z(AakT), z4);
-    img_write(wl + 3 * B1_IMG, W1, fr, fq);
+    img_write(wl + IMG_W, W1, fr, fq);
     f32x4 M1T[4];
     const bf16x8 GTp = pk4z(GT);
 #pragma unroll
-    for (int mb = 0; mb < 4; ++mb) M1T[mb] = mfma16(lds4z(wl + 1 * B1_IMG + (16 * mb + fr) * 32 + 8 * fq), GTp, kh[mb]);
-    img_write(wl + 4 * B1_IMG, M1T, fr, fq);
+    for (int mb = 0; mb < 4; ++mb) M1T[mb] = mfma16(lds4z(wl + IMG_B + (16 * mb + fr) * 32 + 8 * fq), GTp, kh[mb]);
+    img_write(wl + IMG_M, M1T, fr, fq);
     LDS_WAIT();
     const bf16x8 Arbp = pk4z(Arb);
     f32x4 RE[4];
 #pragma unroll
-    for (int mb = 0; mb < 4; ++mb) RE[mb] = mfma16(lds4z(wl + 3 * B1_IMG + (16 * mb + fr) * 32 + 8 * fq), Arbp, rt[mb]);
+    for (int mb = 0; mb < 4; ++mb) RE[mb] = mfma16(lds4z(wl + IMG_W + (16 * mb + fr) * 32 + 8 * fq), Arbp, rt[mb]);
     const f32x4 M2 = mfma16(GTp, Arbp, Ark);
-    {   bf16* w1s = P.W1S + ((size_t)unit * 16 + fr) * 64; bf16* re = P.REFF + ((size_t)unit * 16 + fr) * 64;
-#pragma unroll
-        for (int mb = 0; mb < 4; ++mb) { const int sg = (mb >> 1) * 32 + fq * 8 + (mb & 1) * 4;
-            v2u w; w.x = pk2(W1[mb][0], W1[mb][1]); w.y = pk2(W1[mb][2], W1[mb][3]); *(v2u*)(w1s + sg) = w;
-            w.x = pk2(RE[mb][0], RE[mb][1]); w.y = pk2(RE[mb][2], RE[mb][3]); *(v2u*)(re + sg) = w; }
+    {   bf16* w1s = P.W1S + (size_t)unit * 1024 + fr * 32; bf16* re = P.REFF + (size_t)unit * 1024 + fr * 32;
+#pragma unroll
+        for (int kp = 0; kp < 2; ++kp) { const int sg = kp * 512 + fq * 8;
+            v4u w; w.x = pk2(W1[2 * kp][0], W1[2 * kp][1]); w.y = pk2(W1[2 * kp][2], W1[2 * kp][3]); w.z = pk2(W1[2 * kp + 1][0], W1[2 * kp + 1][1]); w.w = pk2(W1[2 * kp + 1][2], W1[2 * kp + 1][3]); *(v4u*)(w1s + sg) = w;
+            w.x = pk2(RE[2 * kp][0], RE[2 * kp][1]); w.y = pk2(RE[2 * kp][2], RE[2 * kp][3]); w.z = pk2(RE[2 * kp + 1][0], RE[2 * kp + 1][1]); w.w = pk2(RE[2 * kp + 1][2], RE[2 * kp + 1][3]); *(v4u*)(re + sg) = w; }
         const v2u m2p = {pk2(M2[0], M2[1]), pk2(M2[2], M2[3])};
 #pragma unroll
         for (int mb = 0; mb < 4; ++mb) {
-            const v2u bq = *(const LAS v2u*)(wl + 1 * B1_IMG + (16 * mb + fr) * 32 + 8 * fq), mq = *(const LAS v2u*)(wl + 4 * B1_IMG + (16 * mb + fr) * 32 + 8 * fq);
+            const v2u bq = *(const LAS v2u*)(wl + IMG_B + (16 * mb + fr) * 32 + 8 * fq), mq = *(const LAS v2u*)(wl + IMG_M + (16 * mb + fr) * 32 + 8 * fq);
             *(v4u*)(P.BM + (((size_t)unit * 64 + 16 * mb + fr) * 4 + fq) * 8) = (v4u){bq.x, bq.y, mq.x, mq.y};
-            const v2u vq = *(const LAS v2u*)(wl + 2 * B1_IMG + (16 * mb + fr) * 32 + 8 * fq);
+            const v2u vq = *(const LAS v2u*)(wl + IMG_V + (16 * mb + fr) * 32 + 8 * fq);
             P.REC[((size_t)unit * 4 + mb) * 64 + lane] = (v4u){vq.x, vq.y, m2p.x, m2p.y}; }
     }
     LDS_WAIT();
@@ -858,9 +902,9 @@
 struct ChainIn { bf16x8 w1[2], re[2], bm[4]; v4u rec; f32x4 gc[4]; };
 template <int MODE> DI void chain_load(ChainIn& c, const RwkvP& P, int unit, int rb, int lane) {
     const int fr = lane & 15, fq = lane >> 4;
-    const bf16* w1s = P.W1S + ((size_t)unit * 16 + fr) * 64 + fq * 8;
-    c.w1[0] = ld8(w1s); c.w1[1] = ld8(w1s + 32);
-    if (MODE == 2) { const bf16* re = P.REFF + ((size_t)unit * 16 + fr) * 64 + fq * 8; c.re[0] = ld8(re); c.re[1] = ld8(re + 32); }
+    const bf16* w1s = P.W1S + (size_t)unit * 1024 + fr * 32 + fq * 8;
+    c.w1[0] = ld8(w1s); c.w1[1] = ld8(w1s + 512);
+    if (MODE == 2) { const bf16* re = P.REFF + (size_t)unit * 1024 + fr * 32 + fq * 8; c.re[0] = ld8(re); c.re[1] = ld8(re + 512); }
 #pragma unroll
     for (int mb = 0; mb < 4; ++mb) { c.bm[mb] = ld8(P.BM + (((size_t)unit * 64 + 16 * mb + fr) * 4 + fq) * 8); c.gc[mb] = *(const f32x4*)(P.GC + (size_t)unit * 64 + 16 * mb + 4 * fq); }
     if (MODE != 1) c.rec = P.REC[((size_t)unit * 4 + rb) * 64 + lane];
@@ -935,7 +979,7 @@
 #pragma unroll
     for (int mb = 0; mb < 4; ++mb)
 #pragma unroll
-        for (int e = 0; e < 4; ++e) PSEGT[sb + (size_t)(16 * mb + 4 * fq + e) * 64 + 16 * rb + fr] = SP[mb][e];
+        for (int e = 0; e < 4; ++e) PSEGT[sb + (size_t)((mb * 2 + (rb >> 1)) * 2 + (rb & 1)) * 256 + ((4 * fq + e) + 16 * (fr >> 2)) * 4 + (fr & 3)] = SP[mb][e];
 }
 DI void split_hl(const f32x4 a, const f32x4 b, bf16x8& hi, bf16x8& lo) {
     f32x4 ah, bh;
@@ -948,7 +992,7 @@
     f32x4 S[4]; for (int mb = 0; mb < 4; ++mb) S[mb] = (f32x4){0.f, 0.f, 0.f, 0.f};
     f32x4 pc[4][2][2], pn[4][2][2];
 #define P2_LOAD(PD_, GP_) do { const size_t sb_ = ((size_t)seq * NSEG + (GP_)) * 4096; _Pragma("unroll") for (int mb = 0; mb < 4; ++mb) { \
-        _Pragma("unroll") for (int ks = 0; ks < 2; ++ks) { const float* pr_ = PSEGT + sb_ + (size_t)(16 * mb + fr) * 64 + 32 * ks + 4 * fq; PD_[mb][ks][0] = *(const f32x4*)pr_; PD_[mb][ks][1] = *(const f32x4*)(pr_ + 16); } } } while (0)
+        _Pragma("unroll") for (int ks = 0; ks < 2; ++ks) { const float* pr_ = PSEGT + sb_ + (size_t)((mb * 2 + ks) * 2) * 256 + (fr + 16 * fq) * 4; PD_[mb][ks][0] = *(const f32x4*)pr_; PD_[mb][ks][1] = *(const f32x4*)(pr_ + 256); } } } while (0)
     if (g > 0) P2_LOAD(pc, 0);
     for (int gp = 0; gp < g; ++gp) {
         f32x4 qc[4];
@@ -1058,7 +1102,7 @@
         const f32x16 acc = dec_gemm((const bf16*)(D.dec + DEC_XB2), D.win + (size_t)(32 * u) * DM, DM, red, wave, lane);
         if (wave != 0) return;
         if (fold) dec_row_stats((const float*)(D.dec + DEC_ST2), sc, lane);
-        const float c1 = fold ? D.c1in[n] : 0.f, c2 = fold ? D.c2in[n] : 0.f; const int on = n < 1024 ? swap45(n) : n;
+        const float c1 = fold ? D.c1in[n] : 0.f, c2 = fold ? D.c2in[n] : 0.f; const int on = n < 1024 ? lgcl2orig(n) : n;
         float* PD = (float*)(D.dec + DEC_PD);
 #pragma unroll
         for (int i = 0; i < 16; ++i) { const int row = crow(i, hi); float mu = 0.f, rs = 1.f; if (fold) { mu = sc[2 * row]; rs = sc[2 * row + 1]; } PD[(size_t)row * NIN + on] = (acc[i] - mu * c1) * rs + c2; }
```

New measurement: 3.185 ms. 6.9% less time.
